# Kernel tuning notes

Hardware: AMD Instinct MI355X
Metric: run time of the kernel (lower is better)

The kernel has to match this reference:

```python
"""One inference step of a hybrid diffusion / flow-matching backbone (4 interleaved layers) for two request groups sharing the same weights.

Layer i uses token mixer (i mod 3): 0 = multi-head latent attention (DeepSeek-V3 style, low-rank KV, decoupled rotary key, QK-norm, 2-D axial rotary on latent tokens); 1 = Conformer convolution module; 2 = bidirectional Mamba-2 SSD (grouped heads, chunked scan). Every layer is followed by a SwiGLU FFN. Every sub-layer: pre-RMSNorm, adaLN shift/scale from SiLU(cond) through a per-layer linear map, gated residual. Context tokens use cond = c_ctx and read only context tokens; latent tokens use cond = c and read cached context + all latent tokens.

Inputs:
  x_prompt  (BATCH, SEQ, D_MODEL)          context tokens of new requests (group i)
  x_sample  (DEC_BATCH, DEC_SEQ, D_MODEL)  noisy latent tokens, grid width GRID_W (group ii)
  cache_ckv (DEC_BATCH, N_MLA, PAST_LEN, KV_LORA)   cached normalised compressed context KV latents
  cache_kpe (DEC_BATCH, N_MLA, PAST_LEN, QK_ROPE)   cached context decoupled rotary keys (no position)
  state_ssm (DEC_BATCH, N_SSD, 2, SSD_HEADS, SSD_HEADDIM, SSD_STATE)  final context scan states (fwd, bwd)
  c (DEC_BATCH, D_MODEL), c_ctx (D_MODEL,) conditioning vectors; then the weights.
Output tuple:
  (y_prompt (BATCH, SEQ, D_MODEL), y_sample (DEC_BATCH, DEC_SEQ, D_MODEL),
   new_ckv (BATCH, N_MLA, SEQ, KV_LORA), new_kpe (BATCH, N_MLA, SEQ, QK_ROPE),
   new_ssm (BATCH, N_SSD, 2, SSD_HEADS, SSD_HEADDIM, SSD_STATE))
"""
import jax, jax.numpy as jnp
from jax import lax
import numpy as np

D_MODEL = 1024
BATCH = 16
SEQ = 256
DEPTH = 4
DEC_BATCH = 4
DEC_SEQ = 1024
PAST_LEN = 256

GRID_W = 64
N_MIXERS = 3
N_MLA = (DEPTH + 2) // N_MIXERS
N_CONV = (DEPTH + 1) // N_MIXERS
N_SSD = DEPTH // N_MIXERS

MLA_HEADS = 16
QK_NOPE = 64
QK_ROPE = 32
QK_DIM = QK_NOPE + QK_ROPE
V_HEAD = 64
Q_LORA = 384
KV_LORA = 256
ROPE_AXIS = QK_ROPE // 2
ROPE_BASE = 10000.0
Q_BLOCK = 128

CONV_WIDTH = 31

SSD_INNER = 2 * D_MODEL
SSD_HEADDIM = 64
SSD_HEADS = SSD_INNER // SSD_HEADDIM
SSD_GROUPS = 4
SSD_STATE = 128
SSD_CONV = 5
SSD_CONV_DIM = SSD_INNER + 2 * SSD_GROUPS * SSD_STATE
SSD_IN_DIM = SSD_INNER + SSD_CONV_DIM + 2 * SSD_HEADS
CHUNK = 128

FFN_HIDDEN = ((8 * D_MODEL + 3 * 256 - 1) // (3 * 256)) * 256
EPS = 1e-6


def rmsnorm(x, g):
    x32 = x.astype(jnp.float32)
    y = x32 * lax.rsqrt(jnp.mean(x32 * x32, axis=-1, keepdims=True) + EPS)
    return (y * g.astype(jnp.float32)).astype(x.dtype)


def layernorm(x, g, b):
    x32 = x.astype(jnp.float32)
    xc = x32 - jnp.mean(x32, axis=-1, keepdims=True)
    y = xc * lax.rsqrt(jnp.mean(xc * xc, axis=-1, keepdims=True) + EPS)
    return (y * g.astype(jnp.float32) + b.astype(jnp.float32)).astype(x.dtype)


def adaln(cond, w, b):
    return jnp.split(jax.nn.silu(cond) @ w + b, 6, axis=-1)


def modulate(h, shift, scale):
    return h * (1 + scale) + shift


def swiglu(h, w_in, w_out):
    a, u = jnp.split(h @ w_in, 2, axis=-1)
    return (jax.nn.silu(a) * u) @ w_out


def axial_angles(n_tok):
    rows = n_tok // GRID_W
    row = jnp.repeat(jnp.arange(rows, dtype=jnp.float32), GRID_W)
    col = jnp.tile(jnp.arange(GRID_W, dtype=jnp.float32), rows)
    inv = ROPE_BASE ** (-jnp.arange(0, ROPE_AXIS, 2, dtype=jnp.float32) / ROPE_AXIS)
    return row[:, None] * inv, col[:, None] * inv


def rotate_half(x, ang):
    m = ang.shape[-1]
    cos = jnp.cos(ang)[:, None, :].astype(x.dtype)
    sin = jnp.sin(ang)[:, None, :].astype(x.dtype)
    x1, x2 = x[..., :m], x[..., m:]
    return jnp.concatenate([x1 * cos - x2 * sin, x2 * cos + x1 * sin], axis=-1)


def axial_rope(x, ang_r, ang_c):
    pe = x[..., QK_NOPE:]
    return jnp.concatenate([x[..., :QK_NOPE], rotate_half(pe[..., :ROPE_AXIS], ang_r),
                            rotate_half(pe[..., ROPE_AXIS:], ang_c)], axis=-1)


def attention(q, k, v):
    b, tq, h, dk = q.shape
    scale = dk ** -0.5
    qb = q.reshape(b, tq // Q_BLOCK, Q_BLOCK, h, dk).transpose(1, 0, 2, 3, 4)

    def block(qi):
        s = jnp.einsum('bqhd,bkhd->bhqk', qi, k).astype(jnp.float32) * scale
        p = jax.nn.softmax(s, axis=-1).astype(v.dtype)
        return jnp.einsum('bhqk,bkhd->bqhd', p, v)

    o = lax.map(block, qb)
    return o.transpose(1, 0, 2, 3, 4).reshape(b, tq, h, v.shape[-1])


def mla_queries(h, w_dq, g_q, w_uq, g_qn):
    b, t, _ = h.shape
    q = (rmsnorm(h @ w_dq, g_q) @ w_uq).reshape(b, t, MLA_HEADS, QK_DIM)
    return rmsnorm(q, g_qn)


def mla_kv_latent(h, w_dkv, g_kv):
    kv = h @ w_dkv
    return rmsnorm(kv[..., :KV_LORA], g_kv), kv[..., KV_LORA:]


def mla_keys_values(ckv, kpe, w_ukv, g_kn):
    b, s, _ = ckv.shape
    kv = (ckv @ w_ukv).reshape(b, s, MLA_HEADS, QK_NOPE + V_HEAD)
    k_pe = jnp.broadcast_to(kpe[:, :, None, :], (b, s, MLA_HEADS, QK_ROPE))
    k = jnp.concatenate([kv[..., :QK_NOPE], k_pe], axis=-1)
    return rmsnorm(k, g_kn), kv[..., QK_NOPE:]


def mla_output(q, k, v, w_o):
    b, t = q.shape[:2]
    return attention(q, k, v).reshape(b, t, MLA_HEADS * V_HEAD) @ w_o


def mla_context(h, w_dq, g_q, w_uq, w_dkv, g_kv, w_ukv, g_qn, g_kn, w_o):
    q = mla_queries(h, w_dq, g_q, w_uq, g_qn)
    ckv, kpe = mla_kv_latent(h, w_dkv, g_kv)
    k, v = mla_keys_values(ckv, kpe, w_ukv, g_kn)
    return mla_output(q, k, v, w_o), ckv, kpe


def mla_latent(h, ckv_ctx, kpe_ctx, ang_r, ang_c, w_dq, g_q, w_uq, w_dkv, g_kv, w_ukv, g_qn, g_kn, w_o):
    q = axial_rope(mla_queries(h, w_dq, g_q, w_uq, g_qn), ang_r, ang_c)
    ckv, kpe = mla_kv_latent(h, w_dkv, g_kv)
    k_l, v_l = mla_keys_values(ckv, kpe, w_ukv, g_kn)
    k_l = axial_rope(k_l, ang_r, ang_c)
    k_c, v_c = mla_keys_values(ckv_ctx, kpe_ctx, w_ukv, g_kn)
    k = jnp.concatenate([k_c, k_l], axis=1)
    v = jnp.concatenate([v_c, v_l], axis=1)
    return mla_output(q, k, v, w_o)


def depthwise_conv(x, w, b):
    pad = (w.shape[0] - 1) // 2
    y = lax.conv_general_dilated(x, w[:, None, :], window_strides=(1,), padding=[(pad, pad)],
                                 dimension_numbers=('NWC', 'WIO', 'NWC'),
                                 feature_group_count=x.shape[-1])
    return y + b


def conv_module(h, w_pw1, b_pw1, w_dw, b_dw, g_ln, b_ln, w_pw2, b_pw2):
    a, g = jnp.split(h @ w_pw1 + b_pw1, 2, axis=-1)
    u = a * jax.nn.sigmoid(g)
    u = jax.nn.silu(layernorm(depthwise_conv(u, w_dw, b_dw), g_ln, b_ln))
    return u @ w_pw2 + b_pw2


def ssd_scan(x, dt, a, bm, cm, d_skip, h0):
    '''Chunked SSD. x (b,L,H,P), dt (b,L,H) float32, a (H,) negative, bm/cm (b,L,G,N),
    d_skip (H,), h0 (b,H,P,N). Returns y (b,L,H,P) and final state (b,H,P,N).'''
    f32 = jnp.float32
    b, L, H, P = x.shape
    G, N = bm.shape[-2:]
    R = H // G
    nc = L // CHUNK
    xr = x.astype(f32).reshape(b, nc, CHUNK, G, R, P)
    dtr = dt.reshape(b, nc, CHUNK, G, R)
    br = bm.astype(f32).reshape(b, nc, CHUNK, G, N)
    cr = cm.astype(f32).reshape(b, nc, CHUNK, G, N)
    a_cum = jnp.cumsum(dtr * a.reshape(G, R), axis=2)
    xdt = xr * dtr[..., None]
    ac = jnp.moveaxis(a_cum, 2, -1)
    seg = ac[..., :, None] - ac[..., None, :]
    lower = jnp.tril(jnp.ones((CHUNK, CHUNK), dtype=bool))
    lmat = jnp.exp(jnp.where(lower, seg, -jnp.inf))
    cb = jnp.einsum('bcign,bcjgn->bcgij', cr, br)
    y_diag = jnp.einsum('bcgrij,bcjgrp->bcigrp', cb[:, :, :, None] * lmat, xdt)
    decay_in = jnp.exp(a_cum[:, :, -1:] - a_cum)
    states = jnp.einsum('bcjgn,bcjgrp->bcgrpn', br, xdt * decay_in[..., None])
    chunk_decay = jnp.exp(a_cum[:, :, -1])

    def step(hc, inp):
        st, dec = inp
        return hc * dec[..., None, None] + st, hc

    h_fin, h_prev = lax.scan(step, h0.astype(f32).reshape(b, G, R, P, N),
                             (jnp.moveaxis(states, 1, 0), jnp.moveaxis(chunk_decay, 1, 0)))
    h_prev = jnp.moveaxis(h_prev, 0, 1)
    y_off = jnp.einsum('bcign,bcgrpn->bcigrp', cr, h_prev) * jnp.exp(a_cum)[..., None]
    y = y_diag + y_off + xr * d_skip.astype(f32).reshape(G, R)[..., None]
    return y.reshape(b, L, H, P).astype(x.dtype), h_fin.reshape(b, H, P, N).astype(x.dtype)


def ssd_mixer(h, h0, w_in, w_conv, b_conv, dt_bias, a_log, d_skip, g_norm, w_out):
    b, t, _ = h.shape
    zxbcdt = h @ w_in
    z = zxbcdt[..., :SSD_INNER]
    xbc = jax.nn.silu(depthwise_conv(zxbcdt[..., SSD_INNER:SSD_INNER + SSD_CONV_DIM], w_conv, b_conv))
    dt_raw = zxbcdt[..., SSD_INNER + SSD_CONV_DIM:].reshape(b, t, 2, SSD_HEADS).astype(jnp.float32)
    gn = SSD_GROUPS * SSD_STATE
    x = xbc[..., :SSD_INNER].reshape(b, t, SSD_HEADS, SSD_HEADDIM)
    bm = xbc[..., SSD_INNER:SSD_INNER + gn].reshape(b, t, SSD_GROUPS, SSD_STATE)
    cm = xbc[..., SSD_INNER + gn:].reshape(b, t, SSD_GROUPS, SSD_STATE)
    dt = jax.nn.softplus(dt_raw + dt_bias.astype(jnp.float32))
    a = -jnp.exp(a_log.astype(jnp.float32))
    flip = lambda u: jnp.flip(u, axis=1)
    y_f, s_f = ssd_scan(x, dt[:, :, 0], a[0], bm, cm, d_skip[0], h0[:, 0])
    y_b, s_b = ssd_scan(flip(x), flip(dt[:, :, 1]), a[1], flip(bm), flip(cm), d_skip[1], h0[:, 1])
    y = (y_f + flip(y_b)).reshape(b, t, SSD_INNER)
    yz = (y * jax.nn.silu(z)).reshape(b, t, SSD_GROUPS, SSD_INNER // SSD_GROUPS)
    y = rmsnorm(yz, g_norm.reshape(SSD_GROUPS, SSD_INNER // SSD_GROUPS)).reshape(b, t, SSD_INNER)
    return y @ w_out, jnp.stack([s_f, s_b], axis=1)


def setup_inputs(seed: int = 0) -> dict:
    key = jax.random.key(seed)
    ks = iter(jax.random.split(key, 48))
    f32 = jnp.float32
    D = D_MODEL

    def nrm(shape, scale=1.0):
        return jax.random.normal(next(ks), shape, f32) * scale

    def gain(shape):
        return 1.0 + nrm(shape, 0.05)

    dt0 = jnp.exp(jax.random.uniform(next(ks), (N_SSD, 2, SSD_HEADS), f32,
                                     minval=np.log(0.001), maxval=np.log(0.1)))
    return {
        'x_prompt': nrm((BATCH, SEQ, D)),
        'x_sample': nrm((DEC_BATCH, DEC_SEQ, D)),
        'cache_ckv': nrm((DEC_BATCH, N_MLA, PAST_LEN, KV_LORA)),
        'cache_kpe': nrm((DEC_BATCH, N_MLA, PAST_LEN, QK_ROPE)),
        'state_ssm': nrm((DEC_BATCH, N_SSD, 2, SSD_HEADS, SSD_HEADDIM, SSD_STATE), 0.1),
        'c': nrm((DEC_BATCH, D)),
        'c_ctx': nrm((D,)),
        'w_ada': nrm((DEPTH, D, 6 * D), 0.5 * D ** -0.5),
        'b_ada': nrm((DEPTH, 6 * D), 0.02),
        'g_norm1': gain((DEPTH, D)),
        'g_norm2': gain((DEPTH, D)),
        'mla_w_dq': nrm((N_MLA, D, Q_LORA), D ** -0.5),
        'mla_g_q': gain((N_MLA, Q_LORA)),
        'mla_w_uq': nrm((N_MLA, Q_LORA, MLA_HEADS * QK_DIM), Q_LORA ** -0.5),
        'mla_w_dkv': nrm((N_MLA, D, KV_LORA + QK_ROPE), D ** -0.5),
        'mla_g_kv': gain((N_MLA, KV_LORA)),
        'mla_w_ukv': nrm((N_MLA, KV_LORA, MLA_HEADS * (QK_NOPE + V_HEAD)), KV_LORA ** -0.5),
        'mla_g_qn': gain((N_MLA, QK_DIM)),
        'mla_g_kn': gain((N_MLA, QK_DIM)),
        'mla_w_o': nrm((N_MLA, MLA_HEADS * V_HEAD, D), (MLA_HEADS * V_HEAD) ** -0.5),
        'cv_w_pw1': nrm((N_CONV, D, 2 * D), D ** -0.5),
        'cv_b_pw1': nrm((N_CONV, 2 * D), 0.02),
        'cv_w_dw': nrm((N_CONV, CONV_WIDTH, D), CONV_WIDTH ** -0.5),
        'cv_b_dw': nrm((N_CONV, D), 0.02),
        'cv_g_ln': gain((N_CONV, D)),
        'cv_b_ln': nrm((N_CONV, D), 0.02),
        'cv_w_pw2': nrm((N_CONV, D, D), D ** -0.5),
        'cv_b_pw2': nrm((N_CONV, D), 0.02),
        'ssd_w_in': nrm((N_SSD, D, SSD_IN_DIM), D ** -0.5),
        'ssd_w_conv': nrm((N_SSD, SSD_CONV, SSD_CONV_DIM), SSD_CONV ** -0.5),
        'ssd_b_conv': nrm((N_SSD, SSD_CONV_DIM), 0.02),
        'ssd_dt_bias': dt0 + jnp.log(-jnp.expm1(-dt0)),
        'ssd_a_log': jnp.log(jax.random.uniform(next(ks), (N_SSD, 2, SSD_HEADS), f32, minval=1.0, maxval=16.0)),
        'ssd_d': gain((N_SSD, 2, SSD_HEADS)),
        'ssd_g_norm': gain((N_SSD, SSD_INNER)),
        'ssd_w_out': nrm((N_SSD, SSD_INNER, D), SSD_INNER ** -0.5),
        'ffn_w_in': nrm((DEPTH, D, 2 * FFN_HIDDEN), D ** -0.5),
        'ffn_w_out': nrm((DEPTH, FFN_HIDDEN, D), FFN_HIDDEN ** -0.5),
    }


def reference(x_prompt, x_sample, cache_ckv, cache_kpe, state_ssm, c, c_ctx,
              w_ada, b_ada, g_norm1, g_norm2,
              mla_w_dq, mla_g_q, mla_w_uq, mla_w_dkv, mla_g_kv, mla_w_ukv, mla_g_qn, mla_g_kn, mla_w_o,
              cv_w_pw1, cv_b_pw1, cv_w_dw, cv_b_dw, cv_g_ln, cv_b_ln, cv_w_pw2, cv_b_pw2,
              ssd_w_in, ssd_w_conv, ssd_b_conv, ssd_dt_bias, ssd_a_log, ssd_d, ssd_g_norm, ssd_w_out,
              ffn_w_in, ffn_w_out):
    ang_r, ang_c = axial_angles(x_sample.shape[1])
    cond_ctx = c_ctx[None, None, :]
    cond_lat = c[:, None, :]
    xp, xs = x_prompt, x_sample
    ckv_list, kpe_list, ssm_list = [], [], []
    for i in range(DEPTH):
        kind, j = i % N_MIXERS, i // N_MIXERS
        p_sh1, p_sc1, p_g1, p_sh2, p_sc2, p_g2 = adaln(cond_ctx, w_ada[i], b_ada[i])
        s_sh1, s_sc1, s_g1, s_sh2, s_sc2, s_g2 = adaln(cond_lat, w_ada[i], b_ada[i])
        hp = modulate(rmsnorm(xp, g_norm1[i]), p_sh1, p_sc1)
        hs = modulate(rmsnorm(xs, g_norm1[i]), s_sh1, s_sc1)
        if kind == 0:
            mw = (mla_w_dq[j], mla_g_q[j], mla_w_uq[j], mla_w_dkv[j], mla_g_kv[j],
                  mla_w_ukv[j], mla_g_qn[j], mla_g_kn[j], mla_w_o[j])
            op, ckv, kpe = mla_context(hp, *mw)
            os_ = mla_latent(hs, cache_ckv[:, j], cache_kpe[:, j], ang_r, ang_c, *mw)
            ckv_list.append(ckv)
            kpe_list.append(kpe)
        elif kind == 1:
            cw = (cv_w_pw1[j], cv_b_pw1[j], cv_w_dw[j], cv_b_dw[j], cv_g_ln[j], cv_b_ln[j],
                  cv_w_pw2[j], cv_b_pw2[j])
            op = conv_module(hp, *cw)
            os_ = conv_module(hs, *cw)
        else:
            sw = (ssd_w_in[j], ssd_w_conv[j], ssd_b_conv[j], ssd_dt_bias[j], ssd_a_log[j],
                  ssd_d[j], ssd_g_norm[j], ssd_w_out[j])
            h0 = jnp.zeros((xp.shape[0], 2, SSD_HEADS, SSD_HEADDIM, SSD_STATE), xp.dtype)
            op, st = ssd_mixer(hp, h0, *sw)
            os_, _ = ssd_mixer(hs, state_ssm[:, j], *sw)
            ssm_list.append(st)
        xp = xp + p_g1 * op
        xs = xs + s_g1 * os_
        hp = modulate(rmsnorm(xp, g_norm2[i]), p_sh2, p_sc2)
        hs = modulate(rmsnorm(xs, g_norm2[i]), s_sh2, s_sc2)
        xp = xp + p_g2 * swiglu(hp, ffn_w_in[i], ffn_w_out[i])
        xs = xs + s_g2 * swiglu(hs, ffn_w_in[i], ffn_w_out[i])
    new_ckv = jnp.stack(ckv_list, axis=1)
    new_kpe = jnp.stack(kpe_list, axis=1)
    new_ssm = jnp.stack(ssm_list, axis=1)
    return (xp, xs, new_ckv, new_kpe, new_ssm)
```

## Files before the change

kernel.hip:

```cpp
#include <hip/hip_runtime.h>
#include <cstdint>
#include <cstdio>

constexpr int DM = 1024, T = 8192, TP = 4096;
constexpr int NCTX = 1024;
constexpr int QL = 384, KVL = 256, ROPE = 32, NOPE = 64, QKD = 96, VH = 64, NH = 16;
constexpr int FFH = 2816;
constexpr int SSI = 2048, SSH = 32, SSP = 64, SSN = 128, SSG = 4, SSCD = 3072, SSIN = 5184;
constexpr float EPS = 1e-6f;
constexpr size_t OUT_YP = 0, OUT_CKV = 8388608, OUT_KPE = 10485760, OUT_SSM = 10747904;

__device__ __forceinline__ int cond_of_row(int r) { return r < TP ? 0 : 1 + ((r - TP) >> 10); }
__device__ __forceinline__ void row_pos(int r, int& t, int& L) { if (r < TP) { t = r & 255; L = 256; } else { t = (r - TP) & 1023; L = 1024; } }
__device__ __forceinline__ float softplus_f(float x) { return fmaxf(x, 0.f) + log1pf(expf(-fabsf(x))); }

__device__ __forceinline__ float rope_inv(int i) { return i == 0 ? 1.f : i == 1 ? 0.31622776601683794f : i == 2 ? 0.1f : i == 3 ? 0.031622776601683794f : i == 4 ? 0.01f : i == 5 ? 0.0031622776601683794f : i == 6 ? 0.001f : 0.00031622776601683794f; }

__device__ __forceinline__ int olane() { int l; asm volatile("v_mbcnt_lo_u32_b32 %0, -1, 0\n\tv_mbcnt_hi_u32_b32 %0, -1, %0" : "=v"(l)); return l; }
__device__ __forceinline__ int obid() { int b = blockIdx.x; asm volatile("" : "+s"(b)); return b; }
namespace pg8 {
#define PG8_LAS __attribute__((address_space(3)))
typedef unsigned short bf16_t;
typedef short bf16x8 __attribute__((ext_vector_type(8)));
typedef float f32x4 __attribute__((ext_vector_type(4)));
typedef unsigned u32x4 __attribute__((ext_vector_type(4)));
constexpr int BM = 256, BK = 64, HALF = 128, HTB = HALF * BK * 2  , STAGE_BYTES = 8 * HTB, NXCD = 8, WGM = 8;

__host__ __device__ __forceinline__ int lds_byte(int r, int c) { const int st = (r >> 4) * 2 + (c >> 5), rr = r & 15, cc = c & 31, ob = rr * 64 + cc * 2; return st * 1024 + (ob ^ (((ob >> 9) & 1) << 5)); }
__host__ __device__ __forceinline__ void stage_rc(int b, int& R, int& C) { const int st = b / 1024, sb = b % 1024, swz = sb ^ (((sb >> 9) & 1) << 5); R = (st >> 1) * 16 + swz / 64; C = (st & 1) * 32 + (swz % 64) / 2; }
__host__ __device__ __forceinline__ int perm32(int rho) { const int n = rho >> 4, i = rho & 15; return 8 * (i >> 2) + 4 * n + (i & 3); }

struct Unit { int pm, pn; };
struct Gemm { const bf16_t* A; const bf16_t* Bt; int M, N, K; };

struct StaticOrder {
    int nM, nN, nwg, G, c;
    __host__ __device__ void init(int M, int N, int G_, int c_) { nM = M / BM; nN = N / BM; nwg = nM * nN; G = G_; c = c_; }
    __host__ __device__ bool next(int i, Unit& u) const {
        const long L = (long)i * G + c; if (L >= nwg) return false;
        int wgid = (int)L; { const int q = nwg / NXCD, r = nwg % NXCD, xcd = wgid % NXCD, off = wgid / NXCD; wgid = (xcd < r ? xcd * (q + 1) : r * (q + 1) + (xcd - r) * q) + off; }
        const int nig = WGM * nN, gid = wgid / nig, fm = gid * WGM, gsz = (nM - fm) < WGM ? (nM - fm) : WGM;
        u.pm = fm + ((wgid % nig) % gsz); u.pn = (wgid % nig) / gsz; return true;
    }
    __device__ __forceinline__ void a_ready(const Unit&) const {}
    __device__ __forceinline__ void done(const Unit&) const {}
};
__device__ __forceinline__ unsigned cvt_pk_bf16(float lo, float hi) { unsigned r; asm("v_cvt_pk_bf16_f32 %0, %1, %2" : "=v"(r) : "v"(lo), "v"(hi)); return r; }
typedef unsigned u32x2 __attribute__((ext_vector_type(2)));
#define PG8_GAS __attribute__((address_space(1)))
__device__ __forceinline__ void st16(void* p, u32x4 v) { *(PG8_GAS u32x4*)p = v; }
__device__ __forceinline__ void st16f(void* p, f32x4 v) { *(PG8_GAS f32x4*)p = v; }
__device__ __forceinline__ void st8(void* p, u32x2 v) { *(PG8_GAS u32x2*)p = v; }
__device__ __forceinline__ f32x4 ld16f(const float* p) { return *(const PG8_GAS f32x4*)p; }
__device__ __forceinline__ float ld4f(const float* p) { return *(const PG8_GAS float*)p; }
__device__ __forceinline__ float fast_sigmoid(float x) { return __builtin_amdgcn_rcpf(1.f + __builtin_amdgcn_exp2f(-1.4426950408889634f * x)); }
__device__ __forceinline__ unsigned cvt_pk_bf16_p(float lo, float hi) { unsigned r; asm("v_cvt_pk_bf16_f32 %0, %1, %2" : "=v"(r) : "v"(lo), "v"(hi)); return r; }
template <int MODE> __device__ __forceinline__ void glu8(const f32x4 a0, const f32x4 g0, const f32x4 a1, const f32x4 g1, f32x4& o0, f32x4& o1) {
    const f32x4 t0 = (MODE == 0 ? a0 : g0) * -1.4426950408889634f, t1 = (MODE == 0 ? a1 : g1) * -1.4426950408889634f;
    f32x4 e0, e1, r0, r1;
#pragma unroll
    for (int j = 0; j < 4; ++j) { e0[j] = __builtin_amdgcn_exp2f(t0[j]); e1[j] = __builtin_amdgcn_exp2f(t1[j]); }
    const f32x4 d0 = e0 + 1.f, d1 = e1 + 1.f;
#pragma unroll
    for (int j = 0; j < 4; ++j) { r0[j] = __builtin_amdgcn_rcpf(d0[j]); r1[j] = __builtin_amdgcn_rcpf(d1[j]); }
    if (MODE == 0) { o0 = a0 * g0 * r0; o1 = a1 * g1 * r1; } else { o0 = a0 * r0; o1 = a1 * r1; }
}

constexpr int SW_LD = 5632;
__device__ __forceinline__ int cond_of_pm(int pm) { return pm < 16 ? 0 : 1 + ((pm - 16) >> 2); }
__device__ __forceinline__ void stage_rstat_sw(const float* rstat, const float* sw, const Unit& u, int slot, int wid, int lane, PG8_LAS unsigned char* tabs) {
    PG8_LAS unsigned char* tab = tabs + slot * 2048;
    if (wid < 4) __builtin_amdgcn_global_load_lds((const unsigned*)(rstat + u.pm * BM + wid * 64 + lane), (PG8_LAS unsigned*)(tab + wid * 256), 4, 0, 0);
    else __builtin_amdgcn_global_load_lds((const unsigned*)(sw + (size_t)cond_of_pm(u.pm) * SW_LD + u.pn * BM + (wid - 4) * 64 + lane), (PG8_LAS unsigned*)(tab + 1024 + (wid - 4) * 256), 4, 0, 0);
}
template <int NBJ> struct EpiF32 {
    static constexpr bool PERM = false, AFTER_DRAIN = false, STAGE_IN = false;
    float* C; int ldc; const float* rstat; const float* sw;
    template <bool HN> __device__ __forceinline__ void body(const f32x4 (&acc)[2][2][4][2], const Unit& u, int wr, int wc) const {
        const int t_ = olane(), fr = t_ & 15, fq = t_ >> 4;
        const int row0 = u.pm * BM + wr * 64 + fr, col0 = u.pn * (HALF * NBJ) + wc * 32 + 4 * fq;
        float rs[2][4]; f32x4 s4[NBJ][2];
#pragma unroll
        for (int ai = 0; ai < 2; ++ai)
#pragma unroll
            for (int m = 0; m < 4; ++m) rs[ai][m] = HN ? ld4f(rstat + row0 + ai * HALF + m * 16) : 1.f;
#pragma unroll
        for (int bj = 0; bj < NBJ; ++bj)
#pragma unroll
            for (int n = 0; n < 2; ++n) s4[bj][n] = HN ? ld16f(sw + (size_t)cond_of_pm(u.pm) * SW_LD + col0 + bj * HALF + n * 16) : (f32x4){0.f, 0.f, 0.f, 0.f};
        if (HN) {
#pragma unroll
            for (int ai = 0; ai < 2; ++ai)
#pragma unroll
                for (int m = 0; m < 4; ++m) rs[ai][m] = __builtin_amdgcn_rsqf(rs[ai][m] * (1.f / 1024) + 1e-6f);
        }
#pragma unroll
        for (int ai = 0; ai < 2; ++ai)
#pragma unroll
            for (int m = 0; m < 4; ++m) { float* rowp = C + (size_t)(row0 + ai * HALF + m * 16) * ldc + col0;
#pragma unroll
                for (int bj = 0; bj < NBJ; ++bj)
#pragma unroll
                    for (int n = 0; n < 2; ++n) { f32x4 v = acc[ai][bj][m][n]; if (HN) v = v * rs[ai][m] + s4[bj][n]; st16f(rowp + bj * HALF + n * 16, v); } }
    }
    __device__ __forceinline__ void operator()(const f32x4 (&acc)[2][2][4][2], const Unit& u, int wr_, int wc_, int fr_, int fq_, const PG8_LAS unsigned char* tab) const {
        (void)fr_; (void)fq_; (void)tab;
        if (rstat) body<true>(acc, u, wr_, wc_); else body<false>(acc, u, wr_, wc_);
    }
};
struct EpiBf16P {
    static constexpr bool PERM = true, AFTER_DRAIN = false, STAGE_IN = false;
    bf16_t* O; int ldc;
    __device__ __forceinline__ void operator()(const f32x4 (&acc)[2][2][4][2], const Unit& u, int wr_, int wc_, int fr_, int fq_, const PG8_LAS unsigned char* tab) const {
        const int t_ = olane(), wr = wr_, wc = wc_, fr = t_ & 15, fq = t_ >> 4; (void)fr_; (void)fq_; (void)tab;
        const int row0 = u.pm * BM + wr * 64 + fr, col0 = u.pn * BM + wc * 32 + 8 * fq;
#pragma unroll
        for (int ai = 0; ai < 2; ++ai)
#pragma unroll
            for (int m = 0; m < 4; ++m) { bf16_t* rowp = O + (size_t)(row0 + ai * HALF + m * 16) * ldc + col0;
#pragma unroll
                for (int bj = 0; bj < 2; ++bj) { const f32x4 v0 = acc[ai][bj][m][0], v1 = acc[ai][bj][m][1]; u32x4 w;
                    w.x = cvt_pk_bf16(v0[0], v0[1]); w.y = cvt_pk_bf16(v0[2], v0[3]); w.z = cvt_pk_bf16(v1[0], v1[1]); w.w = cvt_pk_bf16(v1[2], v1[3]);
                    st16(rowp + bj * HALF, w); } }
    }
};
struct EpiSsdIn {
    static constexpr bool PERM = true, AFTER_DRAIN = false, STAGE_IN = true;
    bf16_t* Z; bf16_t* XP; float* DT; const float* rstat; const float* sw;
    __device__ __forceinline__ void stage_in(const Unit& u, int slot, int wid, int lane, PG8_LAS unsigned char* tabs) const { stage_rstat_sw(rstat, sw, u, slot, wid, lane, tabs); }
    __device__ __forceinline__ void operator()(const f32x4 (&acc)[2][2][4][2], const Unit& u, int wr_, int wc_, int fr_, int fq_, const PG8_LAS unsigned char* tab) const {
        const int t_ = olane(), wr = wr_, wc = wc_, fr = t_ & 15, fq = t_ >> 4; (void)fr_; (void)fq_;
        const int row0 = u.pm * BM + wr * 64 + fr;
        const PG8_LAS float* trs = (const PG8_LAS float*)tab + wr * 64 + fr; const PG8_LAS float* swp = (const PG8_LAS float*)(tab + 1024) + wc * 32 + 8 * fq;
        if (u.pn < 20) {
            bf16_t* base = u.pn < 8 ? Z : XP; const int ld = u.pn < 8 ? 2048 : 3072, colt = (u.pn < 8 ? u.pn : u.pn - 8) * BM, col0 = colt + wc * 32 + 8 * fq;
#pragma unroll
            for (int ai = 0; ai < 2; ++ai)
#pragma unroll
                for (int m = 0; m < 4; ++m) { bf16_t* rowp = base + (size_t)(row0 + ai * HALF + m * 16) * ld + col0;
                    const float rs = __builtin_amdgcn_rsqf(trs[ai * HALF + m * 16] * (1.f / 1024) + 1e-6f);
#pragma unroll
                    for (int bj = 0; bj < 2; ++bj) { const f32x4 v0 = acc[ai][bj][m][0] * rs + *(const PG8_LAS f32x4*)(swp + bj * HALF), v1 = acc[ai][bj][m][1] * rs + *(const PG8_LAS f32x4*)(swp + bj * HALF + 4); u32x4 w;
                        w.x = cvt_pk_bf16(v0[0], v0[1]); w.y = cvt_pk_bf16(v0[2], v0[3]); w.z = cvt_pk_bf16(v1[0], v1[1]); w.w = cvt_pk_bf16(v1[2], v1[3]);
                        st16(rowp + bj * HALF, w); } }
        } else if (wc < 2) {
#pragma unroll
            for (int ai = 0; ai < 2; ++ai)
#pragma unroll
                for (int m = 0; m < 4; ++m) { float* rp = DT + (size_t)(row0 + ai * HALF + m * 16) * 64 + wc * 32 + 8 * fq;
                    const float rs = __builtin_amdgcn_rsqf(trs[ai * HALF + m * 16] * (1.f / 1024) + 1e-6f);
                    st16f(rp, acc[ai][0][m][0] * rs + *(const PG8_LAS f32x4*)swp); st16f(rp + 4, acc[ai][0][m][1] * rs + *(const PG8_LAS f32x4*)(swp + 4)); }
        }
    }
};
template <int MODE> struct EpiGlu {
    static constexpr bool PERM = false, AFTER_DRAIN = false, STAGE_IN = true;
    bf16_t* O; int ldo; const float* bias; int H; const float* rstat; const float* sw;
    __device__ __forceinline__ void stage_in(const Unit& u, int slot, int wid, int lane, PG8_LAS unsigned char* tabs) const { stage_rstat_sw(rstat, sw, u, slot, wid, lane, tabs); }
    __device__ __forceinline__ void operator()(const f32x4 (&acc)[2][2][4][2], const Unit& u, int wr_, int wc_, int fr_, int fq_, const PG8_LAS unsigned char* tab) const {
        const int t_ = olane(), wr = wr_, wc = wc_, fr = t_ & 15, fq = t_ >> 4; (void)fr_; (void)fq_;
        const int row0 = u.pm * BM + wr * 64 + fr;
        float rs[2][4];
#pragma unroll
        for (int ai = 0; ai < 2; ++ai)
#pragma unroll
            for (int m = 0; m < 4; ++m) rs[ai][m] = ((const PG8_LAS float*)tab)[ai * HALF + wr * 64 + m * 16 + fr];
#pragma unroll
        for (int ai = 0; ai < 2; ++ai)
#pragma unroll
            for (int m = 0; m < 4; ++m) rs[ai][m] = __builtin_amdgcn_rsqf(rs[ai][m] * (1.f / 1024) + 1e-6f);
        const unsigned ldb = (unsigned)ldo * 2u;
        unsigned char* Ob = (unsigned char*)O;
        const int f0 = 128 * u.pn + 32 * wc + 8 * fq;
        f32x4 ba[2], bu[2];
#pragma unroll
        for (int bj = 0; bj < 2; ++bj) {
            ba[bj] = (f32x4){0.f, 0.f, 0.f, 0.f}; bu[bj] = ba[bj];
            if (MODE == 1) { ba[bj] = ld16f(bias + f0 + 4 * bj); bu[bj] = ld16f(bias + H + f0 + 4 * bj); }
            const PG8_LAS float* swp = (const PG8_LAS float*)(tab + 1024) + bj * HALF + wc * 32 + 4 * fq; ba[bj] += *(const PG8_LAS f32x4*)swp; bu[bj] += *(const PG8_LAS f32x4*)(swp + 16);
        }
        const unsigned ob = (unsigned)row0 * ldb + (unsigned)f0 * 2u;
#pragma unroll
        for (int ai = 0; ai < 2; ++ai)
#pragma unroll
            for (int m = 0; m < 4; ++m) {
                const f32x4 a0 = acc[ai][0][m][0] * rs[ai][m] + ba[0], g0 = acc[ai][0][m][1] * rs[ai][m] + bu[0];
                const f32x4 a1 = acc[ai][1][m][0] * rs[ai][m] + ba[1], g1 = acc[ai][1][m][1] * rs[ai][m] + bu[1];
                f32x4 o0, o1; glu8<MODE>(a0, g0, a1, g1, o0, o1);
                u32x4 w; w.x = cvt_pk_bf16_p(o0[0], o0[1]); w.y = cvt_pk_bf16_p(o0[2], o0[3]); w.z = cvt_pk_bf16_p(o1[0], o1[1]); w.w = cvt_pk_bf16_p(o1[2], o1[3]);
                st16(Ob + (size_t)(ob + (unsigned)(ai * HALF + m * 16) * ldb), w); }
    }
};
template <int NBJ> struct EpiResid {
    static constexpr bool PERM = true, AFTER_DRAIN = false, STAGE_IN = false;
    const float* xlo; const float* xhi; float* xout; const float* mods_l; int g_off; const float* bias;
    bf16_t* XG; const float* GT; float* stat;
    template <bool HX> __device__ __forceinline__ void body(const f32x4 (&acc)[2][2][4][2], const Unit& u, int wr, int wc) const {
        const int t_ = olane(), fr = t_ & 15, fq = t_ >> 4;
        const int cond = u.pm < 16 ? 0 : 1 + ((u.pm - 16) >> 2);
        const float* gate = mods_l + (size_t)cond * 6144 + g_off; const unsigned char* xin = (const unsigned char*)(u.pm < 16 ? xlo : xhi);
        const int row0 = u.pm * BM + wr * 64 + fr, col0 = u.pn * (HALF * NBJ) + wc * 32 + 8 * fq;
        const unsigned ob = (unsigned)row0 * 4096u + (unsigned)col0 * 4u;
        f32x4 xo[NBJ][2][2][4];
#pragma unroll
        for (int bj = 0; bj < NBJ; ++bj)
#pragma unroll
            for (int n = 0; n < 2; ++n)
#pragma unroll
                for (int ai = 0; ai < 2; ++ai)
#pragma unroll
                    for (int m = 0; m < 4; ++m) xo[bj][n][ai][m] = ld16f((const float*)(xin + (size_t)(ob + (unsigned)((bj * HALF + n * 4) * 4 + (ai * HALF + m * 16) * 4096))));
        const float* gt = HX ? GT + (size_t)cond * 1024 : nullptr;
        f32x4 g4[NBJ][2], b4[NBJ][2], G4[NBJ][2];
#pragma unroll
        for (int bj = 0; bj < NBJ; ++bj)
#pragma unroll
            for (int n = 0; n < 2; ++n) { const int c = col0 + bj * HALF + n * 4; g4[bj][n] = ld16f(gate + c);
                b4[bj][n] = (f32x4){0.f, 0.f, 0.f, 0.f}; if (bias) b4[bj][n] = ld16f(bias + c);
                G4[bj][n] = (f32x4){0.f, 0.f, 0.f, 0.f}; if (HX) G4[bj][n] = ld16f(gt + c); }
        float ss[2][4];
#pragma unroll
        for (int ai = 0; ai < 2; ++ai)
#pragma unroll
            for (int m = 0; m < 4; ++m) ss[ai][m] = 0.f;
        unsigned char* xo_ = (unsigned char*)xout; unsigned char* xg_ = (unsigned char*)XG;
#pragma unroll
        for (int bj = 0; bj < NBJ; ++bj)
#pragma unroll
            for (int ai = 0; ai < 2; ++ai)
#pragma unroll
                for (int m = 0; m < 4; ++m) { const unsigned off = ob + (unsigned)(bj * HALF * 4 + (ai * HALF + m * 16) * 4096);
                    const f32x4 x0 = xo[bj][0][ai][m] + g4[bj][0] * (acc[ai][bj][m][0] + b4[bj][0]), x1 = xo[bj][1][ai][m] + g4[bj][1] * (acc[ai][bj][m][1] + b4[bj][1]);
                    st16f(xo_ + (size_t)off, x0); st16f(xo_ + (size_t)(off + 16u), x1);
                    if (HX) { const f32x4 y0 = x0 * G4[bj][0], y1 = x1 * G4[bj][1]; u32x4 w;
                        w.x = cvt_pk_bf16_p(y0[0], y0[1]); w.y = cvt_pk_bf16_p(y0[2], y0[3]); w.z = cvt_pk_bf16_p(y1[0], y1[1]); w.w = cvt_pk_bf16_p(y1[2], y1[3]); st16(xg_ + (size_t)(off >> 1), w);
                        const f32x4 q = x0 * x0 + x1 * x1; ss[ai][m] += (q[0] + q[1]) + (q[2] + q[3]); } }
        if (HX) {
#pragma unroll
            for (int ai = 0; ai < 2; ++ai)
#pragma unroll
                for (int m = 0; m < 4; ++m) { float s = ss[ai][m];
                    s += __builtin_bit_cast(float, __builtin_amdgcn_ds_bpermute((t_ ^ 16) << 2, __builtin_bit_cast(int, s)));
                    s += __builtin_bit_cast(float, __builtin_amdgcn_ds_bpermute((t_ ^ 32) << 2, __builtin_bit_cast(int, s)));
                    if (fq == 0) atomicAdd(stat + row0 + ai * HALF + m * 16, s); }
        }
    }
    __device__ __forceinline__ void operator()(const f32x4 (&acc)[2][2][4][2], const Unit& u, int wr_, int wc_, int fr_, int fq_, const PG8_LAS unsigned char* tab) const {
        (void)fr_; (void)fq_; (void)tab;
        if (XG) body<true>(acc, u, wr_, wc_); else body<false>(acc, u, wr_, wc_);
    }
};
template <class Epi, class Sched, bool ALIGN_EPI = false, bool SP2 = false, bool HALFN = false>
__device__ __forceinline__ void gemm_phase(PG8_LAS unsigned char* lds, const Gemm g, const Sched& S, const Epi& E, const int wave_in) {
    const int tid = wave_in * 64 + olane(), wid = __builtin_amdgcn_readfirstlane(tid >> 6), lane = tid & 63, wr = wid >> 2, wc = wid & 3, fr = lane & 15, fq = lane >> 4;
    const int K = g.K, nt = K / BK;
    unsigned voffA[2], voffB[2];
#pragma unroll
    for (int i = 0; i < 2; ++i) { int R, C; stage_rc(tid * 16 + i * 8192, R, C); const int Rb = Epi::PERM ? ((R & ~31) + perm32(R & 31)) : R;
        voffA[i] = (unsigned)(R * K + C) * 2u; voffB[i] = (unsigned)(Rb * K + C) * 2u; }
    const size_t kstep = (size_t)(BK * 2);
    const size_t hstep = (size_t)HALF * K * 2;
    const size_t tstep = 2 * hstep;
    const size_t bstep = HALFN ? hstep : tstep;
    static_assert(!HALFN || SP2, "HALFN is written for the SP2 loop only");
    const unsigned ldsw = (unsigned)wid * 1024u;
    const int aoff = lds_byte(wr * 64 + fr, fq * 8), boff = lds_byte(wc * 32 + fr, fq * 8);
#define PG8_SA(b, h) (((b) * 2 + (h)) * HTB)
#define PG8_SB(b, h) ((4 + (b) * 2 + (h)) * HTB)
#define PG8_STAGE(bufoff, gbase, voff) do { _Pragma("unroll") for (int _i = 0; _i < 2; ++_i) \
        __builtin_amdgcn_global_load_lds((const unsigned*)((const char*)(gbase) + (voff)[_i]), (PG8_LAS unsigned*)(lds + (bufoff) + ldsw + _i * 8192), 16, 0, 0); } while (0)
#define PG8_LDA(dst, b, h) do { _Pragma("unroll") for (int m = 0; m < 4; ++m) _Pragma("unroll") for (int k = 0; k < 2; ++k) dst[m][k] = *(const PG8_LAS bf16x8*)(lds + PG8_SA(b, h) + aoff + m * 2048 + k * 1024); } while (0)
#define PG8_LDB(dst, b, h) do { _Pragma("unroll") for (int n = 0; n < 2; ++n) _Pragma("unroll") for (int k = 0; k < 2; ++k) dst[n][k] = *(const PG8_LAS bf16x8*)(lds + PG8_SB(b, h) + boff + n * 2048 + k * 1024); } while (0)
#define PG8_MMA(ai, bj, At, Bt) do { __builtin_amdgcn_s_setprio(1); _Pragma("unroll") for (int m = 0; m < 4; ++m) _Pragma("unroll") for (int n = 0; n < 2; ++n) _Pragma("unroll") for (int k = 0; k < 2; ++k) \
        acc[ai][bj][m][n] = __builtin_amdgcn_mfma_f32_16x16x32_bf16(Bt[n][k], At[m][k], acc[ai][bj][m][n], 0, 0, 0); __builtin_amdgcn_s_setprio(0); } while (0)
#define PG8_WAIT_V(n) asm volatile("s_waitcnt vmcnt(" #n ")" ::: "memory")
#define PG8_WAIT_L(n) asm volatile("s_waitcnt lgkmcnt(" #n ")" ::: "memory")
#define PG8_BAR __builtin_amdgcn_s_barrier()
#define PG8_SCHED __builtin_amdgcn_sched_barrier(0)
    Unit cur, nxt; int ui = 0;
    if (!S.next(0, cur)) return;
    f32x4 acc[2][2][4][2];
#pragma unroll
    for (int a = 0; a < 2; ++a)
#pragma unroll
        for (int b = 0; b < 2; ++b)
#pragma unroll
            for (int m = 0; m < 4; ++m)
#pragma unroll
                for (int n = 0; n < 2; ++n) acc[a][b][m][n] = (f32x4){0.f, 0.f, 0.f, 0.f};
    bf16x8 At[4][2], B0[2][2], B1[2][2];
    const char* cA = (const char*)g.A + (size_t)cur.pm * tstep; const char* cB = (const char*)g.Bt + (size_t)cur.pn * bstep;
    S.a_ready(cur);
    if constexpr (Epi::STAGE_IN) E.stage_in(cur, 0, wid, lane, lds + STAGE_BYTES);
    if constexpr (HALFN) {
        PG8_STAGE(PG8_SB(0, 0), cB, voffB); PG8_STAGE(PG8_SA(0, 0), cA, voffA); PG8_STAGE(PG8_SA(0, 1), cA + hstep, voffA);
        if (wr == 1) PG8_BAR;
        PG8_WAIT_V(2); PG8_BAR;
        PG8_STAGE(PG8_SB(1, 0), cB + kstep, voffB); PG8_STAGE(PG8_SA(1, 0), cA + kstep, voffA);
        PG8_WAIT_V(4); PG8_BAR;
    } else if constexpr (SP2) {
        PG8_STAGE(PG8_SB(0, 0), cB, voffB); PG8_STAGE(PG8_SB(0, 1), cB + hstep, voffB); PG8_STAGE(PG8_SA(0, 0), cA, voffA); PG8_STAGE(PG8_SA(0, 1), cA + hstep, voffA);
        if (wr == 1) PG8_BAR;
        PG8_WAIT_V(2); PG8_BAR;
        PG8_STAGE(PG8_SB(1, 0), cB + kstep, voffB); PG8_STAGE(PG8_SA(1, 0), cA + kstep, voffA); PG8_STAGE(PG8_SB(1, 1), cB + hstep + kstep, voffB);
        PG8_WAIT_V(6); PG8_BAR;
    } else {
        PG8_STAGE(PG8_SB(0, 0), cB, voffB); PG8_STAGE(PG8_SA(0, 0), cA, voffA); PG8_STAGE(PG8_SB(0, 1), cB + hstep, voffB); PG8_STAGE(PG8_SA(0, 1), cA + hstep, voffA);
        if (wr == 1) PG8_BAR;
        PG8_WAIT_V(4); PG8_BAR;
        PG8_STAGE(PG8_SB(1, 0), cB + kstep, voffB); PG8_STAGE(PG8_SA(1, 0), cA + kstep, voffA); PG8_STAGE(PG8_SB(1, 1), cB + hstep + kstep, voffB);
        PG8_WAIT_V(6); PG8_BAR;
    }
    for (;;) {
        const bool has_next = S.next(ui + 1, nxt);
        const char* nA = has_next ? (const char*)g.A + (size_t)nxt.pm * tstep : cA; const char* nB = has_next ? (const char*)g.Bt + (size_t)nxt.pn * bstep : cB;
        for (int t = 0; t < nt; t += 2) {
            const bool last = (t == nt - 2);
            const char* a1 = cA + (size_t)(t + 1) * kstep;
            const char* a2 = last ? nA : cA + (size_t)(t + 2) * kstep; const char* b2 = last ? nB : cB + (size_t)(t + 2) * kstep;
            const char* a3 = a2 + kstep; const char* b3 = b2 + kstep;
            if (last && has_next) S.a_ready(nxt);
            if constexpr (Epi::STAGE_IN) { if (last && has_next) E.stage_in(nxt, (ui + 1) & 1, wid, lane, lds + STAGE_BYTES); }
            if constexpr (HALFN) {
            PG8_LDB(B0, 0, 0); PG8_SCHED; PG8_LDA(At, 0, 0); PG8_STAGE(PG8_SA(1, 1), a1 + hstep, voffA);
            PG8_WAIT_V(6); PG8_WAIT_L(0); PG8_BAR; PG8_MMA(0, 0, At, B0); PG8_BAR; PG8_SCHED;
            PG8_LDA(At, 0, 1); PG8_STAGE(PG8_SB(0, 0), b2, voffB); PG8_STAGE(PG8_SA(0, 0), a2, voffA);
            PG8_WAIT_V(6); PG8_WAIT_L(0); PG8_BAR; PG8_MMA(1, 0, At, B0); PG8_BAR; PG8_SCHED;
            PG8_LDB(B0, 1, 0); PG8_SCHED; PG8_LDA(At, 1, 0); PG8_STAGE(PG8_SA(0, 1), a2 + hstep, voffA);
            PG8_WAIT_V(6); PG8_WAIT_L(0); PG8_BAR; PG8_MMA(0, 0, At, B0); PG8_BAR; PG8_SCHED;
            PG8_LDA(At, 1, 1); PG8_STAGE(PG8_SB(1, 0), b3, voffB); PG8_STAGE(PG8_SA(1, 0), a3, voffA);
            PG8_WAIT_V(6); PG8_WAIT_L(0); PG8_BAR; PG8_MMA(1, 0, At, B0); PG8_BAR; PG8_SCHED;
            } else if constexpr (SP2) {
            PG8_LDB(B0, 0, 0); PG8_LDB(B1, 0, 1); PG8_SCHED; PG8_LDA(At, 0, 0); PG8_STAGE(PG8_SA(1, 1), a1 + hstep, voffA);
            PG8_WAIT_V(8); PG8_WAIT_L(0); PG8_BAR; PG8_MMA(0, 0, At, B0); PG8_MMA(0, 1, At, B1); PG8_BAR; PG8_SCHED;
            PG8_LDA(At, 0, 1); PG8_STAGE(PG8_SB(0, 0), b2, voffB); PG8_STAGE(PG8_SB(0, 1), b2 + hstep, voffB); PG8_STAGE(PG8_SA(0, 0), a2, voffA);
            PG8_WAIT_V(8); PG8_WAIT_L(0); PG8_BAR; PG8_MMA(1, 0, At, B0); PG8_MMA(1, 1, At, B1); PG8_BAR; PG8_SCHED;
            PG8_LDB(B0, 1, 0); PG8_LDB(B1, 1, 1); PG8_SCHED; PG8_LDA(At, 1, 0); PG8_STAGE(PG8_SA(0, 1), a2 + hstep, voffA);
            PG8_WAIT_V(8); PG8_WAIT_L(0); PG8_BAR; PG8_MMA(0, 0, At, B0); PG8_MMA(0, 1, At, B1); PG8_BAR; PG8_SCHED;
            PG8_LDA(At, 1, 1); PG8_STAGE(PG8_SB(1, 0), b3, voffB); PG8_STAGE(PG8_SB(1, 1), b3 + hstep, voffB); PG8_STAGE(PG8_SA(1, 0), a3, voffA);
            PG8_WAIT_V(8); PG8_WAIT_L(0); PG8_BAR; PG8_MMA(1, 0, At, B0); PG8_MMA(1, 1, At, B1); PG8_BAR; PG8_SCHED;
            } else {
            PG8_LDB(B0, 0, 0); PG8_SCHED; PG8_LDA(At, 0, 0); PG8_STAGE(PG8_SA(1, 1), a1 + hstep, voffA);
            PG8_WAIT_L(8); PG8_BAR; PG8_WAIT_L(0); PG8_MMA(0, 0, At, B0); PG8_BAR; PG8_SCHED;
            PG8_LDB(B1, 0, 1); PG8_STAGE(PG8_SB(0, 0), b2, voffB);
            PG8_BAR; PG8_WAIT_L(0); PG8_MMA(0, 1, At, B1); PG8_BAR;
            PG8_LDA(At, 0, 1); PG8_STAGE(PG8_SA(0, 0), a2, voffA);
            PG8_BAR; PG8_WAIT_L(0); PG8_MMA(1, 0, At, B0); PG8_BAR; PG8_SCHED;
            PG8_STAGE(PG8_SB(0, 1), b2 + hstep, voffB);
            PG8_WAIT_V(6); PG8_BAR; PG8_MMA(1, 1, At, B1); PG8_BAR;
            PG8_LDB(B0, 1, 0); PG8_SCHED; PG8_LDA(At, 1, 0); PG8_STAGE(PG8_SA(0, 1), a2 + hstep, voffA);
            PG8_WAIT_L(8); PG8_BAR; PG8_WAIT_L(0); PG8_MMA(0, 0, At, B0); PG8_BAR; PG8_SCHED;
            PG8_LDB(B1, 1, 1); PG8_STAGE(PG8_SB(1, 0), b3, voffB);
            PG8_BAR; PG8_WAIT_L(0); PG8_MMA(0, 1, At, B1); PG8_BAR;
            PG8_LDA(At, 1, 1); PG8_STAGE(PG8_SA(1, 0), a3, voffA);
            PG8_BAR; PG8_WAIT_L(0); PG8_MMA(1, 0, At, B0); PG8_BAR; PG8_SCHED;
            PG8_STAGE(PG8_SB(1, 1), b3 + hstep, voffB);
            PG8_WAIT_V(6); PG8_BAR; PG8_MMA(1, 1, At, B1); PG8_BAR;
            }
        }
        if constexpr (ALIGN_EPI) { if (wr == 0) PG8_BAR; }
        if constexpr (!Epi::AFTER_DRAIN) { E(acc, cur, wr, wc, fr, fq, lds + STAGE_BYTES + (ui & 1) * 2048); S.done(cur); }
        if (!has_next) break;
#pragma unroll
        for (int a = 0; a < 2; ++a)
#pragma unroll
            for (int b = 0; b < 2; ++b)
#pragma unroll
                for (int m = 0; m < 4; ++m)
#pragma unroll
                    for (int n = 0; n < 2; ++n) acc[a][b][m][n] = (f32x4){0.f, 0.f, 0.f, 0.f};
        cur = nxt; cA = nA; cB = nB; ++ui;
        if constexpr (ALIGN_EPI) { if (wr == 1) PG8_BAR; }
    }
    PG8_WAIT_V(0);
    if constexpr (!ALIGN_EPI) { if (wr == 0) PG8_BAR; }
    PG8_BAR;
    if constexpr (Epi::AFTER_DRAIN) { E.fused(acc, cur, wr, wc, fr, fq, lds, wid, lane); S.done(cur); }
#undef PG8_SA
#undef PG8_SB
#undef PG8_STAGE
#undef PG8_LDA
#undef PG8_LDB
#undef PG8_MMA
#undef PG8_WAIT_V
#undef PG8_WAIT_L
#undef PG8_BAR
#undef PG8_SCHED
}
}
constexpr int NWAVES = 8, NTHR = 512;
constexpr size_t MiB = 1u << 20;
constexpr size_t WS_CTL = 0, CTL_ZERO_BYTES = 1 * MiB;
constexpr size_t WS_MODS = 256 * 1024;
constexpr size_t WS_STAT = 768 * 1024;
constexpr size_t WS_SW = 372 * MiB, WS_GT = 374 * MiB;
constexpr size_t WS_ROPE = 1 * MiB;
constexpr size_t WS_W = 2 * MiB;
constexpr size_t W_MLA = WS_W, MLA_WB = 5898240;
constexpr size_t MW_CAT = 0, MW_UQ = 1572864, MW_UKV = 2752512, MW_O = 3801088;
constexpr size_t W_CV1 = WS_W + 2 * MLA_WB, W_CV2 = W_CV1 + 4 * MiB;
constexpr size_t W_SSI = W_CV2 + 2 * MiB, W_SSO = W_SSI + 11010048;
constexpr size_t W_FF = W_SSO + 4 * MiB, FF_WB = 17301504, FW_IN = 0, FW_OUT = 11534336;
static_assert(W_FF + 4 * FF_WB <= 102 * MiB, "weights region");
constexpr size_t WS_H = 102 * MiB;
constexpr size_t WS_CKV = 118 * MiB, CKV_B = (size_t)(T + NCTX) * KVL * 2;
constexpr size_t WS_AR = 128 * MiB;
constexpr size_t A_LAT = WS_AR, A_QN = A_LAT + 24 * MiB, A_QRAW = A_QN + 6 * MiB, A_KVRAW = A_QRAW + 24 * MiB, A_QB = A_KVRAW + 36 * MiB, A_KB = A_QB + 24 * MiB, A_AO = A_KB + 27 * MiB;
constexpr size_t A_U = WS_AR, A_V = A_U + 16 * MiB;
constexpr size_t A_Z = WS_AR, A_XPRE = A_Z + 32 * MiB, A_DTRAW = A_XPRE + 48 * MiB, A_XBC = A_DTRAW + 2 * MiB, A_DT = A_XBC + 48 * MiB, A_Y = A_DT + 2 * MiB, A_YN = A_XPRE, A_ACUM = A_Y + 64 * MiB;
constexpr size_t A_ACT = WS_AR + 200 * MiB;
static_assert(A_AO + 16 * MiB <= A_ACT && A_ACUM + 2 * MiB <= A_ACT && A_ACT + 44 * MiB <= 384 * MiB, "arena map");
constexpr int CW_BAR = 4096;
constexpr int LDS_BYTES = 163840, RING_BYTES = 131072, MISC_OFF = 163840 - 256, PTAB_OFF_C = MISC_OFF - 512;

#define GAS __attribute__((address_space(1)))
#define LAS __attribute__((address_space(3)))
typedef unsigned short bf16;
typedef unsigned v4u __attribute__((ext_vector_type(4)));
typedef unsigned v2u __attribute__((ext_vector_type(2)));
typedef float v4f __attribute__((ext_vector_type(4)));
typedef float v2f __attribute__((ext_vector_type(2)));
typedef GAS unsigned gu32;
#define LDS_WAIT() asm volatile("s_waitcnt lgkmcnt(0)" ::: "memory")
#define LDS_BARRIER() do { asm volatile("s_waitcnt lgkmcnt(0)" ::: "memory"); __builtin_amdgcn_s_barrier(); asm volatile("" ::: "memory"); } while (0)
#define VM_WAIT() asm volatile("s_waitcnt vmcnt(0)" ::: "memory")
__device__ __forceinline__ unsigned f2bf(float f) { unsigned u = __builtin_bit_cast(unsigned, f); return (u + 0x7fffu + ((u >> 16) & 1u)) >> 16; }
__device__ __forceinline__ unsigned pk2(float lo, float hi) { unsigned r; asm("v_cvt_pk_bf16_f32 %0, %1, %2" : "=v"(r) : "v"(lo), "v"(hi)); return r; }
__device__ __forceinline__ float fast_sig(float x) { return __builtin_amdgcn_rcpf(1.f + __builtin_amdgcn_exp2f(-1.4426950408889634f * x)); }
__device__ __forceinline__ float bflo(unsigned u) { return __builtin_bit_cast(float, u << 16); }
__device__ __forceinline__ float bfhi(unsigned u) { return __builtin_bit_cast(float, u & 0xffff0000u); }
__device__ __forceinline__ float bf2f(bf16 b) { return __builtin_bit_cast(float, (unsigned)b << 16); }

#define XB_TMO      128
#define XB_XCNT(j)  (256  + 64 * (j))
#define XB_XSUB(j)  (1280 + 64 * (j))
#define XB_XGEN(j)  (2304 + 64 * (j))
#define XB_TOP      3328
#define XB_TOPGEN   3392
#define XCD_BAR_WORDS 3456
#define XB_SPIN_CAP (1u << 18)

__device__ __forceinline__ unsigned xb_ld(unsigned* p)              { return __hip_atomic_load(p, __ATOMIC_RELAXED, __HIP_MEMORY_SCOPE_AGENT); }
__device__ __forceinline__ unsigned xb_add(unsigned* p, unsigned v) { return __hip_atomic_fetch_add(p, v, __ATOMIC_RELAXED, __HIP_MEMORY_SCOPE_AGENT); }
__device__ __forceinline__ unsigned xb_xcc_id() { return (unsigned)__builtin_amdgcn_s_getreg((3 << 11) | 20) & 0xFu; }
#define XB_SPIN(cond, bar) do { unsigned _sp = 0; while (cond) { __builtin_amdgcn_s_sleep(1); \
    if ((++_sp & 255u) == 0u) { if (xb_ld(&(bar)[XB_TMO])) break; if (_sp > XB_SPIN_CAP) { atomicAdd(&(bar)[XB_TMO], 1u); break; } } } } while (0)

struct XcdBarrier {
    unsigned* bar; unsigned x;
    volatile LAS unsigned* st;
};

__device__ __forceinline__ XcdBarrier xcd_barrier_post(unsigned* bar, volatile LAS unsigned* st) {
    XcdBarrier b; b.bar = bar; b.x = xb_xcc_id(); b.st = st;
    if (threadIdx.x == 0) (void)xb_add(&bar[XB_XCNT(b.x)], 1u);
    return b;
}
__device__ __forceinline__ void xcd_barrier_complete(unsigned* bar, unsigned x, unsigned& nloc, unsigned& nx) {
    const unsigned G = gridDim.x * gridDim.y * gridDim.z;
    unsigned sum, cnt, mine, sp = 0u;
    for (;;) {
        sum = 0u; cnt = 0u; mine = 0u;
#pragma unroll
        for (unsigned j = 0; j < 16; j += 8) {
            unsigned c[8]; const unsigned* p = bar + XB_XCNT(j);
            asm volatile("global_load_dword %0, %8, off sc1\n\tglobal_load_dword %1, %8, off offset:256 sc1\n\tglobal_load_dword %2, %8, off offset:512 sc1\n\tglobal_load_dword %3, %8, off offset:768 sc1\n\t"
                         "global_load_dword %4, %8, off offset:1024 sc1\n\tglobal_load_dword %5, %8, off offset:1280 sc1\n\tglobal_load_dword %6, %8, off offset:1536 sc1\n\tglobal_load_dword %7, %8, off offset:1792 sc1\n\t"
                         "s_waitcnt vmcnt(0)"
                         : "=&v"(c[0]), "=&v"(c[1]), "=&v"(c[2]), "=&v"(c[3]), "=&v"(c[4]), "=&v"(c[5]), "=&v"(c[6]), "=&v"(c[7]) : "v"(p) : "memory");
#pragma unroll
            for (unsigned i = 0; i < 8; ++i) { sum += c[i]; cnt += (c[i] > 0u) ? 1u : 0u; mine = (j + i == x) ? c[i] : mine; } }
        if (sum == G) break;
        __builtin_amdgcn_s_sleep(1);
        if ((++sp & 255u) == 0u) { if (xb_ld(&bar[XB_TMO])) break; if (sp > XB_SPIN_CAP) { atomicAdd(&bar[XB_TMO], 1u); break; } }
    }
    nloc = mine > 0u ? mine : 1u; nx = cnt > 0u ? cnt : 1u;
}

__device__ __forceinline__ void xcd_barrier(const XcdBarrier& b) {
    asm volatile("s_waitcnt vmcnt(0)" ::: "memory");
    __syncthreads();
    if (threadIdx.x == 0) {
        unsigned* bar = b.bar;
        __builtin_amdgcn_s_waitcnt(0);
        unsigned nloc = b.st[0], nx = b.st[1];
        if (nloc == 0u) { xcd_barrier_complete(bar, b.x, nloc, nx); b.st[0] = nloc; b.st[1] = nx; }
        const unsigned old = xb_add(&bar[XB_XSUB(b.x)], 1u);
        const unsigned gen = old / nloc;
        if (old + 1u == (gen + 1u) * nloc) {
            __builtin_amdgcn_fence(__ATOMIC_RELEASE, "agent");
            asm volatile("s_waitcnt vmcnt(0)" ::: "memory");
            const unsigned og = xb_add(&bar[XB_TOP], 1u);
            const unsigned tg = og / nx;
            if (og + 1u == (tg + 1u) * nx) xb_add(&bar[XB_TOPGEN], 1u);
            else XB_SPIN(xb_ld(&bar[XB_TOPGEN]) == tg, bar);
            __builtin_amdgcn_fence(__ATOMIC_ACQUIRE, "agent");
            xb_add(&bar[XB_XGEN(b.x)], 1u);
            asm volatile("s_waitcnt vmcnt(0)" ::: "memory");
        } else {
            XB_SPIN(xb_ld(&bar[XB_XGEN(b.x)]) == gen, bar);
            __builtin_amdgcn_fence(__ATOMIC_ACQUIRE, "agent");
            asm volatile("s_waitcnt vmcnt(0)" ::: "memory");
        }
    }
    __syncthreads();
}

struct Frame {
    LAS unsigned char* lds; int tid, lane, wave, vcu, G, gw, NGW, bx;
    volatile LAS unsigned* PT;
};
constexpr int PT_OUT = 38, PT_WS = 39;
__device__ __forceinline__ const float* ldp(volatile LAS unsigned* PT, int k) {
    const unsigned lo = __builtin_amdgcn_readfirstlane(PT[2 * k]), hi = __builtin_amdgcn_readfirstlane(PT[2 * k + 1]);
    return (const float*)(((unsigned long long)hi << 32) | lo);
}
#define INP(k) ldp(F.PT, (k))
#define WSP ((unsigned char*)ldp(F.PT, PT_WS))
#define OUTP ((float*)ldp(F.PT, PT_OUT))
enum InIdx { I_XP = 0, I_XS, I_CCKV, I_CKPE, I_SSM, I_C, I_CCTX, I_WADA, I_BADA, I_GN1, I_GN2, I_WDQ, I_GQ, I_WUQ, I_WDKV, I_GKV, I_WUKV, I_GQN, I_GKN, I_WO,
             I_CVW1, I_CVB1, I_CVWD, I_CVBD, I_CVGL, I_CVBL, I_CVW2, I_CVB2, I_SSWI, I_SSWC, I_SSBC, I_SSDTB, I_SSAL, I_SSD, I_SSGN, I_SSWO, I_FFWI, I_FFWO };
__device__ __forceinline__ float shx(float v, int lane, int o) { return __builtin_bit_cast(float, __builtin_amdgcn_ds_bpermute((lane ^ o) << 2, __builtin_bit_cast(int, v))); }
__device__ __forceinline__ float wsum(float v, int lane) {
#pragma unroll
    for (int o = 1; o < 64; o <<= 1) v += shx(v, lane, o);
    return v;
}
constexpr float QSCALE = 0.10206207261596577f * 1.4426950408889634f;

struct P0Item { const float* W; bf16* WT; int K, N, mode, H, roff, k0, n0; };
__device__ __forceinline__ void p0_item_load(const P0Item& J, int lane, v4f (&t)[8]) {
#pragma unroll
    for (int i = 0; i < 8; ++i) t[i] = *(const GAS v4f*)(J.W + (size_t)(J.k0 + 8 * i + (lane >> 3)) * J.N + J.n0 + 4 * (lane & 7));
}
__device__ __forceinline__ void p0_item_finish(const P0Item& J, int lane, const v4f (&t)[8], LAS float* scr) {
#pragma unroll
    for (int i = 0; i < 8; ++i) { LAS float* d = scr + (8 * i + (lane >> 3)) * 33 + 4 * (lane & 7); d[0] = t[i].x; d[1] = t[i].y; d[2] = t[i].z; d[3] = t[i].w; }
    LDS_WAIT(); asm volatile("" ::: "memory");
    const int c = lane & 7;
#pragma unroll
    for (int j = 0; j < 4; ++j) { const int n = (lane >> 3) + 8 * j, col = J.n0 + n; const LAS float* s = scr + (8 * c) * 33 + n;
        int drow;
        if (J.mode == 0) drow = J.roff + col;
        else { const int f = col < J.H ? col : col - J.H; drow = 256 * (f >> 7) + 128 * ((f >> 2) & 1) + 32 * ((f >> 5) & 3) + (col < J.H ? 0 : 16) + 4 * ((f >> 3) & 3) + (f & 3); }
        v4u o; o.x = pk2(s[0 * 33], s[1 * 33]); o.y = pk2(s[2 * 33], s[3 * 33]); o.z = pk2(s[4 * 33], s[5 * 33]); o.w = pk2(s[6 * 33], s[7 * 33]);
        *(GAS v4u*)(J.WT + (size_t)drow * J.K + J.k0 + 8 * c) = o; }
    LDS_WAIT(); asm volatile("" ::: "memory");
}
__device__ __forceinline__ void p0_job(int q, int& inp, size_t& soff, int& K, int& N, size_t& doff, int& mode, int& H, int& roff) {
    mode = 0; H = 0; roff = 0; soff = 0;
    if (q < 10) { const int j = q / 5, t = q % 5; const size_t wb = W_MLA + (size_t)j * MLA_WB;
        if (t == 0) { inp = I_WDQ; soff = (size_t)j * 1024 * 384; K = 1024; N = 384; doff = wb + MW_CAT; }
        else if (t == 1) { inp = I_WDKV; soff = (size_t)j * 1024 * 288; K = 1024; N = 288; doff = wb + MW_CAT; roff = 384; }
        else if (t == 2) { inp = I_WUQ; soff = (size_t)j * 384 * 1536; K = 384; N = 1536; doff = wb + MW_UQ; }
        else if (t == 3) { inp = I_WUKV; soff = (size_t)j * 256 * 2048; K = 256; N = 2048; doff = wb + MW_UKV; }
        else { inp = I_WO; soff = (size_t)j * 1024 * 1024; K = 1024; N = 1024; doff = wb + MW_O; } }
    else if (q == 10) { inp = I_CVW1; K = 1024; N = 2048; doff = W_CV1; mode = 1; H = 1024; }
    else if (q == 11) { inp = I_CVW2; K = 1024; N = 1024; doff = W_CV2; }
    else if (q == 12) { inp = I_SSWI; K = 1024; N = 5184; doff = W_SSI; }
    else if (q == 13) { inp = I_SSWO; K = 2048; N = 1024; doff = W_SSO; }
    else { const int l = (q - 14) >> 1, t = (q - 14) & 1;
        if (t == 0) { inp = I_FFWI; soff = (size_t)l * 1024 * 5632; K = 1024; N = 5632; doff = W_FF + (size_t)l * FF_WB + FW_IN; mode = 1; H = 2816; }
        else { inp = I_FFWO; soff = (size_t)l * 2816 * 1024; K = 2816; N = 1024; doff = W_FF + (size_t)l * FF_WB + FW_OUT; } }
}
constexpr int P0_NITEMS = 2 * ((1024 / 64) * (384 / 32) + (1024 / 64) * (288 / 32) + (384 / 64) * (1536 / 32) + (256 / 64) * (2048 / 32) + (1024 / 64) * (1024 / 32))
                        + (1024 / 64) * (2048 / 32) + (1024 / 64) * (1024 / 32) + (1024 / 64) * (5184 / 32) + (2048 / 64) * (1024 / 32)
                        + 4 * ((1024 / 64) * (5632 / 32) + (2816 / 64) * (1024 / 32));
__device__ __forceinline__ void p0_prologue(Frame& F) {
    unsigned char* ws = WSP;
    LAS float* s = (LAS float*)F.lds;
    for (int i = F.tid; i < 5 * 1024; i += NTHR) { const int cc = i >> 10, k = i & 1023; const float v = cc == 0 ? INP(I_CCTX)[k] : INP(I_C)[(cc - 1) * 1024 + k]; s[i] = v / (1.f + expf(-v)); }
    __syncthreads();
    float* mods = (float*)(ws + WS_MODS);
    for (int it = F.bx; it < 192; it += F.G) {
        const int l = it / 48, r = it % 48, cb = r / 16, ks = r % 16, n = cb * 2048 + 4 * F.tid;
        const float* W = INP(I_WADA) + (size_t)l * 1024 * 6144 + (size_t)(ks * 64) * 6144 + n;
        v4f acc[5];
#pragma unroll
        for (int cc = 0; cc < 5; ++cc) acc[cc] = (v4f){0.f, 0.f, 0.f, 0.f};
#pragma unroll 1
        for (int kb = 0; kb < 64; kb += 16) {
            v4f wv[16];
#pragma unroll
            for (int k = 0; k < 16; ++k) wv[k] = *(const GAS v4f*)(W + (size_t)(kb + k) * 6144);
#pragma unroll
            for (int k = 0; k < 16; ++k)
#pragma unroll
                for (int cc = 0; cc < 5; ++cc) acc[cc] += wv[k] * s[cc * 1024 + ks * 64 + kb + k];
        }
        LAS float* tbl = s + 5 * 1024;
        __syncthreads();
#pragma unroll
        for (int cc = 0; cc < 5; ++cc) *(LAS v4f*)(tbl + cc * 2048 + 4 * F.tid) = acc[cc];
        __syncthreads();
        const float* bp = INP(I_BADA) + l * 6144 + cb * 2048;
#pragma unroll
        for (int q = 0; q < 4; ++q) { const int col = q * 512 + F.tid; const float bb = ks == 0 ? bp[col] : 0.f;
#pragma unroll
            for (int cc = 0; cc < 5; ++cc) atomicAdd(&mods[((size_t)l * 5 + cc) * 6144 + cb * 2048 + col], tbl[cc * 2048 + col] + bb); }
    }
    __syncthreads();
    LAS float* scr = (LAS float*)(F.lds + F.wave * 8448);
    for (int it = F.gw; it < P0_NITEMS; it += 2 * F.NGW) {
        P0Item J[2]; bool have1 = it + F.NGW < P0_NITEMS;
#pragma unroll
        for (int e = 0; e < 2; ++e) {
            int r = e == 0 ? it : (have1 ? it + F.NGW : it), inp = 0, K = 64, N = 32, mode = 0, H = 0, roff = 0; size_t soff = 0, doff = 0;
#pragma unroll 1
            for (int q = 0; q < 22; ++q) { p0_job(q, inp, soff, K, N, doff, mode, H, roff); const int ni = (K / 64) * (N / 32); if (r < ni) break; r -= ni; }
            const int nblk = N / 32;
            J[e].W = INP(inp) + soff; J[e].WT = (bf16*)(ws + doff); J[e].K = K; J[e].N = N; J[e].mode = mode; J[e].H = H; J[e].roff = roff; J[e].k0 = 64 * (r / nblk); J[e].n0 = 32 * (r % nblk);
        }
        v4f t0[8], t1[8];
        p0_item_load(J[0], F.lane, t0); p0_item_load(J[1], F.lane, t1);
        p0_item_finish(J[0], F.lane, t0, scr);
        if (have1) p0_item_finish(J[1], F.lane, t1, scr);
    }
    for (int it = F.gw; it < 384; it += F.NGW) {
        bf16* rowp = it < 192 ? (bf16*)(ws + W_MLA + (it / 96) * MLA_WB + MW_CAT) + (size_t)(672 + it % 96) * 1024 : (bf16*)(ws + W_SSI) + (size_t)(5184 + it - 192) * 1024;
        const v4u z = {0u, 0u, 0u, 0u}; ((GAS v4u*)rowp)[F.lane] = z; ((GAS v4u*)rowp)[64 + F.lane] = z;
    }
    for (int it = F.gw; it < 2048; it += F.NGW) {
        const int j = it >> 10, rr = it & 1023, b = rr >> 8, sq = rr & 255;
        const v4f v = ((const GAS v4f*)(INP(I_CCKV) + (((size_t)b * 2 + j) * 256 + sq) * 256))[F.lane];
        v2u o; o.x = pk2(v.x, v.y); o.y = pk2(v.z, v.w);
        ((GAS v2u*)((bf16*)(ws + WS_CKV + j * CKV_B) + (size_t)(T + rr) * 256))[F.lane] = o;
    }
    if (F.bx == 0) for (int i = F.tid; i < 640; i += NTHR) { const int pos = i >> 3, fi = i & 7; const float p = (float)(pos < 16 ? pos : pos - 16);
        const float a = p * rope_inv(fi); float* tab = (float*)(ws + WS_ROPE); tab[2 * i] = cosf(a); tab[2 * i + 1] = sinf(a); }
}

__device__ __forceinline__ void rp_normmod(Frame& F, const float* xlo, const float* xhi, const float* g, const float* mods_l, int sh_off, int sc_off, bf16* h) {
    for (int base = F.gw; base < T; base += 4 * F.NGW) {
        v4f v[4][4]; float ss[4]; int rows[4];
#pragma unroll
        for (int k = 0; k < 4; ++k) { const int row = base + k * F.NGW; rows[k] = row < T ? row : base;
            const GAS v4f* xr = (const GAS v4f*)((rows[k] < TP ? xlo : xhi) + (size_t)rows[k] * 1024) + F.lane;
#pragma unroll
            for (int j = 0; j < 4; ++j) v[k][j] = xr[64 * j]; }
#pragma unroll
        for (int k = 0; k < 4; ++k) { float s = 0.f;
#pragma unroll
            for (int j = 0; j < 4; ++j) s += (v[k][j].x * v[k][j].x + v[k][j].y * v[k][j].y) + (v[k][j].z * v[k][j].z + v[k][j].w * v[k][j].w);
            ss[k] = s; }
#pragma unroll
        for (int o = 1; o < 64; o <<= 1) {
#pragma unroll
            for (int k = 0; k < 4; ++k) ss[k] += shx(ss[k], F.lane, o); }
#pragma unroll
        for (int j = 0; j < 4; ++j) { const int c = 4 * F.lane + 256 * j; const v4f g4 = *(const GAS v4f*)(g + c);
#pragma unroll
            for (int k = 0; k < 4; ++k) { const float r = rsqrtf(ss[k] * (1.f / 1024) + EPS); const float* m = mods_l + (size_t)cond_of_row(rows[k]) * 6144;
                const v4f sc = *(const GAS v4f*)(m + sc_off + c), sh = *(const GAS v4f*)(m + sh_off + c);
                const v4f o = v[k][j] * r * g4 * (sc + 1.f) + sh; v2u w; w.x = pk2(o.x, o.y); w.y = pk2(o.z, o.w);
                *(GAS v2u*)(h + (size_t)rows[k] * 1024 + c) = w; } }
    }
}
__device__ __forceinline__ void rp_mla_fin1(Frame& F, const float* lat, const float* gq, const float* gkv, bf16* qn, bf16* ckv, float* out, int j) {
    for (int row = F.gw; row < T; row += F.NGW) {
        const float* lr = lat + (size_t)row * 768;
        v2f q[3]; float ss = 0.f;
#pragma unroll
        for (int i = 0; i < 3; ++i) { q[i] = *(const GAS v2f*)(lr + 2 * F.lane + 128 * i); ss += q[i].x * q[i].x + q[i].y * q[i].y; }
        float r = rsqrtf(wsum(ss, F.lane) * (1.f / 384) + EPS);
#pragma unroll
        for (int i = 0; i < 3; ++i) { const int c = 2 * F.lane + 128 * i; *(GAS unsigned*)(qn + (size_t)row * 384 + c) = pk2(q[i].x * r * gq[c], q[i].y * r * gq[c + 1]); }
        v2f k[2]; ss = 0.f;
#pragma unroll
        for (int i = 0; i < 2; ++i) { k[i] = *(const GAS v2f*)(lr + 384 + 2 * F.lane + 128 * i); ss += k[i].x * k[i].x + k[i].y * k[i].y; }
        r = rsqrtf(wsum(ss, F.lane) * (1.f / 256) + EPS);
#pragma unroll
        for (int i = 0; i < 2; ++i) { const int c = 2 * F.lane + 128 * i; const float c0 = k[i].x * r * gkv[c], c1 = k[i].y * r * gkv[c + 1];
            *(GAS unsigned*)(ckv + (size_t)row * 256 + c) = pk2(c0, c1);
            if (row < TP) { v2f o; o.x = c0; o.y = c1; *(GAS v2f*)(out + OUT_CKV + (((size_t)(row >> 8) * 2 + j) * 256 + (row & 255)) * 256 + c) = o; } }
        if (row < TP && F.lane < 32) out[OUT_KPE + (((size_t)(row >> 8) * 2 + j) * 256 + (row & 255)) * 32 + F.lane] = lr[640 + F.lane];
    }
}
__device__ __forceinline__ void rope32_tab(float* pe, int t, const float* tab) {
    const v2f* tr = (const v2f*)tab + (t >> 6) * 8; const v2f* tc = (const v2f*)tab + (16 + (t & 63)) * 8;
#pragma unroll
    for (int i = 0; i < 8; ++i) {
        v2f cs = tr[i]; float x1 = pe[i], x2 = pe[i + 8]; pe[i] = x1 * cs.x - x2 * cs.y; pe[i + 8] = x2 * cs.x + x1 * cs.y;
        cs = tc[i]; x1 = pe[16 + i]; x2 = pe[24 + i]; pe[16 + i] = x1 * cs.x - x2 * cs.y; pe[24 + i] = x2 * cs.x + x1 * cs.y;
    }
}
__device__ __forceinline__ void ld8(const bf16* p, float* d) { const v4u w = *(const GAS v4u*)p; d[0] = bflo(w.x); d[1] = bfhi(w.x); d[2] = bflo(w.y); d[3] = bfhi(w.y); d[4] = bflo(w.z); d[5] = bfhi(w.z); d[6] = bflo(w.w); d[7] = bfhi(w.w); }
__device__ __forceinline__ void st8(bf16* p, const float* d) { v4u w; w.x = pk2(d[0], d[1]); w.y = pk2(d[2], d[3]); w.z = pk2(d[4], d[5]); w.w = pk2(d[6], d[7]); *(GAS v4u*)p = w; }
__device__ __forceinline__ void rp_tables(Frame& F) {
    unsigned char* ws = WSP; const float* mods = (const float*)(ws + WS_MODS); float* GTb = (float*)(ws + WS_GT); float* SWb = (float*)(ws + WS_SW);
    for (int idx = F.bx * NTHR + F.tid; idx < 8 * 5 * 1024; idx += F.G * NTHR) {
        const int s = idx / 5120, r = idx % 5120, c = r >> 10, k = r & 1023, layer = s >> 1;
        const float g = (s & 1) ? INP(I_GN2)[layer * 1024 + k] : INP(I_GN1)[layer * 1024 + k];
        GTb[idx] = g * (1.f + mods[((size_t)layer * 5 + c) * 6144 + ((s & 1) ? 4096 : 1024) + k]);
    }
    constexpr int NR1 = 5632, NR2 = 2048, NR4 = 5376, NR6 = 768;
    constexpr int TOT = 4 * NR1 + NR2 + NR4 + NR6;
    for (int it = F.gw; it < TOT / 4; it += F.NGW) {
        int s, n; const bf16* Wt; const int i4 = 4 * it;
        if (i4 < 4 * NR1) { const int l = i4 / NR1; n = i4 % NR1; s = 2 * l + 1; Wt = (const bf16*)(ws + W_FF + (size_t)l * FF_WB + FW_IN); }
        else if (i4 < 4 * NR1 + NR2) { n = i4 - 4 * NR1; s = 2; Wt = (const bf16*)(ws + W_CV1); }
        else if (i4 < 4 * NR1 + NR2 + NR4) { n = i4 - 4 * NR1 - NR2; s = 4; Wt = (const bf16*)(ws + W_SSI); }
        else { n = i4 - 4 * NR1 - NR2 - NR4; s = 6; Wt = (const bf16*)(ws + W_MLA + MLA_WB + MW_CAT); }
        const int layer = s >> 1, shoff = (s & 1) ? 3072 : 0;
        v4u wr[4][2];
#pragma unroll
        for (int r = 0; r < 4; ++r) { wr[r][0] = *(const GAS v4u*)(Wt + (size_t)(n + r) * 1024 + 16 * F.lane); wr[r][1] = *(const GAS v4u*)(Wt + (size_t)(n + r) * 1024 + 16 * F.lane + 8); }
        float acc[4][5];
#pragma unroll
        for (int r = 0; r < 4; ++r)
#pragma unroll
            for (int c = 0; c < 5; ++c) acc[r][c] = 0.f;
#pragma unroll
        for (int c = 0; c < 5; ++c) { const float* sp = mods + ((size_t)layer * 5 + c) * 6144 + shoff + 16 * F.lane;
            const v4f s0 = *(const GAS v4f*)sp, s1 = *(const GAS v4f*)(sp + 4), s2 = *(const GAS v4f*)(sp + 8), s3 = *(const GAS v4f*)(sp + 12);
#pragma unroll
            for (int r = 0; r < 4; ++r) { const v4u a = wr[r][0], b2 = wr[r][1];
                acc[r][c] = (s0.x * bflo(a.x) + s0.y * bfhi(a.x) + s0.z * bflo(a.y) + s0.w * bfhi(a.y)) + (s1.x * bflo(a.z) + s1.y * bfhi(a.z) + s1.z * bflo(a.w) + s1.w * bfhi(a.w))
                          + (s2.x * bflo(b2.x) + s2.y * bfhi(b2.x) + s2.z * bflo(b2.y) + s2.w * bfhi(b2.y)) + (s3.x * bflo(b2.z) + s3.y * bfhi(b2.z) + s3.z * bflo(b2.w) + s3.w * bfhi(b2.w)); } }
#pragma unroll
        for (int o = 1; o < 64; o <<= 1) {
#pragma unroll
            for (int r = 0; r < 4; ++r)
#pragma unroll
                for (int c = 0; c < 5; ++c) acc[r][c] += shx(acc[r][c], F.lane, o); }
        if (F.lane < 20) { const int r = F.lane / 5, c = F.lane % 5; float v = 0.f;
#pragma unroll
            for (int rr = 0; rr < 4; ++rr)
#pragma unroll
                for (int cc = 0; cc < 5; ++cc) v = (rr == r && cc == c) ? acc[rr][cc] : v;
            SWb[((size_t)s * 5 + c) * 5632 + n + r] = v; }
    }
}
__device__ __forceinline__ void rp_mla_fin2(Frame& F, const bf16* qraw, const bf16* kvraw, const float* lat, const float* ckpe_j, const float* gqn, const float* gkn, const float* tab, bf16* Q, bf16* K) {
    for (int idx = F.bx * NTHR + F.tid; idx < T * 32; idx += F.G * NTHR) {
        const int row = idx >> 5, hd = (idx >> 1) & 15, hf = idx & 1; const bool latent = row >= TP; const int tl = (row - TP) & 1023;
        float v[48]; float ss = 0.f;
#pragma unroll
        for (int i = 0; i < 6; ++i) ld8(qraw + (size_t)row * 1536 + hd * 96 + hf * 48 + 8 * i, v + 8 * i);
#pragma unroll
        for (int d = 0; d < 48; ++d) ss += v[d] * v[d];
        ss += shx(ss, F.lane, 1);
        const float r = rsqrtf(ss * (1.f / 96) + EPS) * QSCALE;
#pragma unroll
        for (int d = 0; d < 48; ++d) v[d] = v[d] * r * gqn[hf * 48 + d];
        if (latent && hf) rope32_tab(v + 16, tl, tab);
#pragma unroll
        for (int i = 0; i < 6; ++i) st8(Q + ((size_t)row * 16 + hd) * 96 + hf * 48 + 8 * i, v + 8 * i);
    }
    asm volatile("" ::: "memory");
    for (int idx = F.bx * NTHR + F.tid; idx < (T + NCTX) * 32; idx += F.G * NTHR) {
        const int row = idx >> 5, hd = (idx >> 1) & 15, hf = idx & 1; const bool latent = row >= TP && row < T; const int tl = (row - TP) & 1023;
        float v[48]; float ss = 0.f;
        if (hf == 0) {
#pragma unroll
            for (int i = 0; i < 6; ++i) ld8(kvraw + (size_t)row * 2048 + hd * 128 + 8 * i, v + 8 * i);
        } else {
#pragma unroll
            for (int i = 0; i < 2; ++i) ld8(kvraw + (size_t)row * 2048 + hd * 128 + 48 + 8 * i, v + 8 * i);
            const float* kp = row < T ? lat + (size_t)row * 768 + 640 : ckpe_j + ((size_t)((row - T) >> 8) * 2 * 256 + ((row - T) & 255)) * 32;
#pragma unroll
            for (int i = 0; i < 8; ++i) { const v4f p4 = *(const GAS v4f*)(kp + 4 * i); v[16 + 4 * i] = p4.x; v[17 + 4 * i] = p4.y; v[18 + 4 * i] = p4.z; v[19 + 4 * i] = p4.w; }
        }
#pragma unroll
        for (int d = 0; d < 48; ++d) ss += v[d] * v[d];
        ss += shx(ss, F.lane, 1);
        const float r = rsqrtf(ss * (1.f / 96) + EPS);
#pragma unroll
        for (int d = 0; d < 48; ++d) v[d] = v[d] * r * gkn[hf * 48 + d];
        if (latent && hf) rope32_tab(v + 16, tl, tab);
#pragma unroll
        for (int i = 0; i < 6; ++i) st8(K + ((size_t)row * 16 + hd) * 96 + hf * 48 + 8 * i, v + 8 * i);
    }
}
__device__ __forceinline__ void rp_dwconv(Frame& F, const bf16* u, const float* wdw, const float* bdw, const float* gln, const float* bln, bf16* vout) {
    LAS float* red = (LAS float*)F.lds;
    const int c = 2 * F.tid;
    for (int it = F.vcu; it < T / 16; it += F.G) {
        const int row0 = 16 * it; int t0, L; row_pos(row0, t0, L);
        v2f w[31];
#pragma unroll
        for (int k = 0; k < 31; ++k) w[k] = *(const GAS v2f*)(wdw + k * 1024 + c);
        const v2f bb = *(const GAS v2f*)(bdw + c);
        unsigned pk[46];
#pragma unroll
        for (int rr = 0; rr < 46; ++rr) { const int tt = t0 - 15 + rr; const bool ok = tt >= 0 && tt < L;
            pk[rr] = *(const GAS unsigned*)(u + (size_t)(ok ? row0 - 15 + rr : row0) * 1024 + c); }
        __builtin_amdgcn_sched_barrier(0);
#pragma unroll
        for (int rr = 0; rr < 46; ++rr) { const int tt = t0 - 15 + rr; pk[rr] = (tt >= 0 && tt < L) ? pk[rr] : 0u; }
        v2f yy[16];
#pragma unroll
        for (int r = 0; r < 16; ++r) yy[r] = bb;
#pragma unroll
        for (int rr = 0; rr < 46; ++rr) {
            const v2f x = (v2f){bflo(pk[rr]), bfhi(pk[rr])};
#pragma unroll
            for (int r = 0; r < 16; ++r) { const int k = rr - r; if (k >= 0 && k < 31) yy[r] += x * w[k]; }
        }
        float y0[16], y1[16];
#pragma unroll
        for (int r = 0; r < 16; ++r) { y0[r] = yy[r].x; y1[r] = yy[r].y; }
        float s[16];
#pragma unroll
        for (int r = 0; r < 16; ++r) s[r] = y0[r] + y1[r];
#pragma unroll
        for (int o = 1; o < 64; o <<= 1) {
#pragma unroll
            for (int r = 0; r < 16; ++r) s[r] += shx(s[r], F.lane, o); }
        __syncthreads();
        if (F.lane < 16) { float v = s[0];
#pragma unroll
            for (int r = 1; r < 16; ++r) v = F.lane == r ? s[r] : v;
            red[F.wave * 16 + F.lane] = v; }
        __syncthreads();
        float mean[16];
#pragma unroll
        for (int r = 0; r < 16; ++r) { float m = 0.f;
#pragma unroll
            for (int wv = 0; wv < 8; ++wv) m += red[wv * 16 + r];
            mean[r] = m * (1.f / 1024); }
#pragma unroll
        for (int r = 0; r < 16; ++r) { y0[r] -= mean[r]; y1[r] -= mean[r]; s[r] = y0[r] * y0[r] + y1[r] * y1[r]; }
#pragma unroll
        for (int o = 1; o < 64; o <<= 1) {
#pragma unroll
            for (int r = 0; r < 16; ++r) s[r] += shx(s[r], F.lane, o); }
        __syncthreads();
        if (F.lane < 16) { float v = s[0];
#pragma unroll
            for (int r = 1; r < 16; ++r) v = F.lane == r ? s[r] : v;
            red[F.wave * 16 + F.lane] = v; }
        __syncthreads();
        const v2f gg = *(const GAS v2f*)(gln + c), bl = *(const GAS v2f*)(bln + c);
#pragma unroll
        for (int r = 0; r < 16; ++r) { float q = 0.f;
#pragma unroll
            for (int wv = 0; wv < 8; ++wv) q += red[wv * 16 + r];
            const float rs = rsqrtf(q * (1.f / 1024) + EPS);
            const float z0 = y0[r] * rs * gg.x + bl.x, z1 = y1[r] * rs * gg.y + bl.y;
            *(GAS unsigned*)(vout + (size_t)(row0 + r) * 1024 + c) = pk2(z0 * fast_sig(z0), z1 * fast_sig(z1)); }
    }
    __syncthreads();
}
__device__ __forceinline__ void rp_ssd_conv(Frame& F, const bf16* xpre, const float* dtraw, const float* wc, const float* bc, const float* dtb, const float* alog, bf16* xbc, float* dt, float* acum) {
    for (int idx = F.bx * NTHR + F.tid; idx < (T / 32) * 384; idx += F.G * NTHR) {
        const int seg = idx / 384, cg = idx - seg * 384, c0 = 8 * cg, row0 = 32 * seg; int t0, L; row_pos(row0, t0, L);
        v2f w2[5][4], b2[4];
#pragma unroll
        for (int k = 0; k < 5; ++k) { const v4f a = *(const GAS v4f*)(wc + k * 3072 + c0), b = *(const GAS v4f*)(wc + k * 3072 + c0 + 4);
            w2[k][0] = (v2f){a.x, a.y}; w2[k][1] = (v2f){a.z, a.w}; w2[k][2] = (v2f){b.x, b.y}; w2[k][3] = (v2f){b.z, b.w}; }
        { const v4f a = *(const GAS v4f*)(bc + c0), b = *(const GAS v4f*)(bc + c0 + 4); b2[0] = (v2f){a.x, a.y}; b2[1] = (v2f){a.z, a.w}; b2[2] = (v2f){b.x, b.y}; b2[3] = (v2f){b.z, b.w}; }
        const bf16* base = xpre + (size_t)row0 * 3072 + c0;
#define SSC_OK(j) ((t0 + (j)) >= 0 && (t0 + (j)) < L)
#define SSC_LD(j) (*(const GAS v4u*)(base + (ptrdiff_t)(SSC_OK(j) ? (j) : 0) * 3072))
        v4u carry[4], cur[8], nxt[8];
#pragma unroll
        for (int k = 0; k < 4; ++k) carry[k] = SSC_LD(k - 2);
#pragma unroll
        for (int k = 0; k < 8; ++k) cur[k] = SSC_LD(k + 2);
        __builtin_amdgcn_sched_barrier(0);
#pragma unroll
        for (int k = 0; k < 4; ++k) if (!SSC_OK(k - 2)) carry[k] = (v4u){0u, 0u, 0u, 0u};
#pragma unroll
        for (int k = 0; k < 8; ++k) if (!SSC_OK(k + 2)) cur[k] = (v4u){0u, 0u, 0u, 0u};
#pragma unroll
        for (int c = 0; c < 4; ++c) {
            if (c < 3) {
#pragma unroll
                for (int k = 0; k < 8; ++k) nxt[k] = SSC_LD(8 * c + 10 + k); }
            __builtin_amdgcn_sched_barrier(0);
            v2f acc[8][4];
#pragma unroll
            for (int o = 0; o < 8; ++o)
#pragma unroll
                for (int p2 = 0; p2 < 4; ++p2) acc[o][p2] = b2[p2];
#pragma unroll
            for (int q = 0; q < 12; ++q) { const v4u rw = q < 4 ? carry[q] : cur[q - 4];
                const v2f x0 = (v2f){bflo(rw.x), bfhi(rw.x)}, x1 = (v2f){bflo(rw.y), bfhi(rw.y)}, x2 = (v2f){bflo(rw.z), bfhi(rw.z)}, x3 = (v2f){bflo(rw.w), bfhi(rw.w)};
#pragma unroll
                for (int o = 0; o < 8; ++o) { const int k = q - o; if (k >= 0 && k < 5) { acc[o][0] += x0 * w2[k][0]; acc[o][1] += x1 * w2[k][1]; acc[o][2] += x2 * w2[k][2]; acc[o][3] += x3 * w2[k][3]; } } }
#pragma unroll
            for (int o = 0; o < 8; ++o) { v4u ow;
                { const v2f v = acc[o][0]; ow.x = pk2(v.x * fast_sig(v.x), v.y * fast_sig(v.y)); } { const v2f v = acc[o][1]; ow.y = pk2(v.x * fast_sig(v.x), v.y * fast_sig(v.y)); }
                { const v2f v = acc[o][2]; ow.z = pk2(v.x * fast_sig(v.x), v.y * fast_sig(v.y)); } { const v2f v = acc[o][3]; ow.w = pk2(v.x * fast_sig(v.x), v.y * fast_sig(v.y)); }
                *(GAS v4u*)(xbc + (size_t)(row0 + 8 * c + o) * 3072 + c0) = ow; }
#pragma unroll
            for (int k = 0; k < 4; ++k) carry[k] = cur[4 + k];
            if (c < 3) {
#pragma unroll
                for (int k = 0; k < 8; ++k) cur[k] = SSC_OK(8 * c + 10 + k) ? nxt[k] : (v4u){0u, 0u, 0u, 0u}; }
        }
#undef SSC_OK
#undef SSC_LD
    }
    for (int it = F.gw; it < 64 * 64; it += F.NGW) {
        const int ch = it >> 6, e = it & 63, dir = e >> 5, row0 = 128 * ch, lane = F.lane;
        const float aa = -expf(alog[e]), bb = dtb[e];
        const int i0 = dir == 0 ? lane : 127 - lane, i1 = dir == 0 ? lane + 64 : 63 - lane;
        const float d0 = softplus_f(dtraw[(size_t)(row0 + i0) * 64 + e] + bb), d1 = softplus_f(dtraw[(size_t)(row0 + i1) * 64 + e] + bb);
        float s0 = d0 * aa, s1 = d1 * aa;
#pragma unroll
        for (int o = 1; o < 64; o <<= 1) { const float u0 = __builtin_bit_cast(float, __builtin_amdgcn_ds_bpermute((lane - o) << 2, __builtin_bit_cast(int, s0))), u1 = __builtin_bit_cast(float, __builtin_amdgcn_ds_bpermute((lane - o) << 2, __builtin_bit_cast(int, s1)));
            if (lane >= o) { s0 += u0; s1 += u1; } }
        s1 += __builtin_bit_cast(float, __builtin_amdgcn_readlane(__builtin_bit_cast(int, s0), 63));
        dt[(size_t)(row0 + i0) * 64 + e] = d0; dt[(size_t)(row0 + i1) * 64 + e] = d1;
        acum[(size_t)(row0 + i0) * 64 + e] = s0; acum[(size_t)(row0 + i1) * 64 + e] = s1;
    }
}
__device__ __forceinline__ void rp_ssd_gate(Frame& F, const bf16* y, const bf16* z, const float* gn, bf16* yn) {
    for (int row = F.gw; row < T; row += F.NGW) {
#pragma unroll
        for (int g = 0; g < 4; ++g) { const int c0 = g * 512 + 8 * F.lane; float zz[8], v[8]; ld8(z + (size_t)row * 2048 + c0, zz);
            float yb[8]; ld8(y + (size_t)row * 2048 + c0, v); ld8(y + (size_t)(T + row) * 2048 + c0, yb);
#pragma unroll
            for (int i = 0; i < 8; ++i) v[i] += yb[i];
            float ss = 0.f;
#pragma unroll
            for (int i = 0; i < 8; ++i) { v[i] = v[i] * zz[i] * fast_sig(zz[i]); ss += v[i] * v[i]; }
            const float r = rsqrtf(wsum(ss, F.lane) * (1.f / 512) + EPS);
#pragma unroll
            for (int i = 0; i < 8; ++i) v[i] = v[i] * r * gn[c0 + i];
            st8(yn + (size_t)row * 2048 + c0, v); }
    }
}

typedef short a_bf16x8 __attribute__((ext_vector_type(8)));
typedef short a_s16x4 __attribute__((ext_vector_type(4)));
typedef float a_f32x16 __attribute__((ext_vector_type(16)));
typedef float a_f32x2 __attribute__((ext_vector_type(2))); typedef __bf16 a_bf16x2 __attribute__((ext_vector_type(2)));
__device__ __forceinline__ unsigned a_cvtpk(float lo, float hi) { a_f32x2 v = {lo, hi}; a_bf16x2 b = __builtin_convertvector(v, a_bf16x2); return __builtin_bit_cast(unsigned, b); }
__device__ __forceinline__ a_s16x4 a_vtr(const LAS unsigned char* p) { return __builtin_bit_cast(a_s16x4, __builtin_amdgcn_ds_read_tr16_b64_v4i16((LAS a_s16x4*)p)); }
constexpr int AT_KS = 208, AT_VS = 192, AT_KB = 64 * AT_KS, AT_VB = 64 * AT_VS, AT_VOFF = 2 * AT_KB;
__device__ __forceinline__ void at_tile(Frame& F, LAS unsigned char* lds, int buf, int lane, const a_bf16x8 (&qf)[6], a_f32x16& o0, a_f32x16& o1, float& m, float& l) {
    const int r32 = lane & 31, hi = lane >> 5;
    a_f32x16 p0, p1;
#pragma unroll
    for (int r = 0; r < 16; ++r) { p0[r] = 0.f; p1[r] = 0.f; }
    { const LAS unsigned char* kp = lds + buf * AT_KB + r32 * AT_KS + hi * 16;
#pragma unroll
      for (int s = 0; s < 6; ++s) { const a_bf16x8 a0 = *(const LAS a_bf16x8*)(kp + 32 * s), a1 = *(const LAS a_bf16x8*)(kp + 32 * AT_KS + 32 * s);
          p0 = __builtin_amdgcn_mfma_f32_32x32x16_bf16(a0, qf[s], p0, 0, 0, 0); p1 = __builtin_amdgcn_mfma_f32_32x32x16_bf16(a1, qf[s], p1, 0, 0, 0); } }

    float mx = fmaxf(p0[0], p1[0]);
#pragma unroll
    for (int r = 1; r < 16; ++r) mx = fmaxf(mx, fmaxf(p0[r], p1[r]));
    mx = fmaxf(mx, shx(mx, lane, 32));
    const float mn = fmaxf(m, mx), alpha = __builtin_amdgcn_exp2f(m - mn); m = mn;
    float ps = 0.f;
#pragma unroll
    for (int r = 0; r < 16; ++r) { p0[r] = __builtin_amdgcn_exp2f(p0[r] - mn); p1[r] = __builtin_amdgcn_exp2f(p1[r] - mn); ps += p0[r] + p1[r]; }
    l = l * alpha + ps;
#pragma unroll
    for (int r = 0; r < 16; ++r) { o0[r] *= alpha; o1[r] *= alpha; }
    v4u pw[4];
    pw[0] = (v4u){a_cvtpk(p0[0], p0[1]), a_cvtpk(p0[2], p0[3]), a_cvtpk(p0[4], p0[5]), a_cvtpk(p0[6], p0[7])};
    pw[1] = (v4u){a_cvtpk(p0[8], p0[9]), a_cvtpk(p0[10], p0[11]), a_cvtpk(p0[12], p0[13]), a_cvtpk(p0[14], p0[15])};
    pw[2] = (v4u){a_cvtpk(p1[0], p1[1]), a_cvtpk(p1[2], p1[3]), a_cvtpk(p1[4], p1[5]), a_cvtpk(p1[6], p1[7])};
    pw[3] = (v4u){a_cvtpk(p1[8], p1[9]), a_cvtpk(p1[10], p1[11]), a_cvtpk(p1[12], p1[13]), a_cvtpk(p1[14], p1[15])};

    const LAS unsigned char* vp0 = lds + AT_VOFF + buf * AT_VB + (4 * hi + ((lane & 15) >> 2)) * AT_VS + (16 * ((lane >> 4) & 1) + 4 * (lane & 3)) * 2;
    a_s16x4 vl0[4], vh0[4], vl1[4], vh1[4];
#pragma unroll
    for (int bs = 0; bs < 4; ++bs) { const LAS unsigned char* vq = vp0 + (16 * bs) * AT_VS; vl0[bs] = a_vtr(vq); vh0[bs] = a_vtr(vq + 8 * AT_VS); vl1[bs] = a_vtr(vq + 64); vh1[bs] = a_vtr(vq + 8 * AT_VS + 64); }
#pragma unroll
    for (int bs = 0; bs < 4; ++bs) {
        const a_bf16x8 v0 = (a_bf16x8){vl0[bs][0], vl0[bs][1], vl0[bs][2], vl0[bs][3], vh0[bs][0], vh0[bs][1], vh0[bs][2], vh0[bs][3]}, v1 = (a_bf16x8){vl1[bs][0], vl1[bs][1], vl1[bs][2], vl1[bs][3], vh1[bs][0], vh1[bs][1], vh1[bs][2], vh1[bs][3]};
        const a_bf16x8 pb = __builtin_bit_cast(a_bf16x8, pw[bs]);
        o0 = __builtin_amdgcn_mfma_f32_32x32x16_bf16(v0, pb, o0, 0, 0, 0); o1 = __builtin_amdgcn_mfma_f32_32x32x16_bf16(v1, pb, o1, 0, 0, 0); }
}
__device__ __forceinline__ void ph_attn(Frame& F, const bf16* Q, const bf16* K, const bf16* KV, bf16* AO) {
    const int lane = F.lane, r32 = lane & 31, hi = lane >> 5, wave = F.wave, tid = F.tid;
    LAS unsigned char* lds = F.lds;
    const int kr_a = tid / 12, kp_a = tid % 12, kr_b = (tid + 512) / 12, kp_b = (tid + 512) % 12, vr = tid >> 3, vp = tid & 7;
    const bool has_b = tid < 256;
    for (int uu = F.vcu; uu < 512; uu += F.G) {
        int head, q0, NT, kbase_ctx, kbase_lat;
        if (uu < 256) { const int seq = uu >> 4; head = uu & 15; q0 = seq * 256; NT = 4; kbase_ctx = seq * 256; kbase_lat = 0; }
        else { const int u2 = uu - 256, b = u2 >> 6, qb = u2 & 3; head = (u2 >> 2) & 15; q0 = TP + b * 1024 + qb * 256; NT = 20; kbase_ctx = T + b * 256; kbase_lat = TP + b * 1024; }
        a_bf16x8 qf[6];
        { const bf16* qp = Q + ((size_t)(q0 + wave * 32 + r32) * 16 + head) * 96 + hi * 8;
#pragma unroll
          for (int s = 0; s < 6; ++s) qf[s] = *(const GAS a_bf16x8*)(qp + 16 * s); }
        a_f32x16 o0, o1;
#pragma unroll
        for (int r = 0; r < 16; ++r) { o0[r] = 0.f; o1[r] = 0.f; }
        float m = -INFINITY, l = 0.f;
        v4u ka0, kb0, vv0, ka1, kb1, vv1, ka2, kb2_, vv2;
#define AT_LOAD(t, KA, KB2, VV) do { const int kr0_ = (t) < 4 ? kbase_ctx + 64 * (t) : kbase_lat + 64 * ((t) - 4); \
            KA = *(const GAS v4u*)(K + ((size_t)(kr0_ + kr_a) * 16 + head) * 96 + kp_a * 8); \
            if (has_b) KB2 = *(const GAS v4u*)(K + ((size_t)(kr0_ + kr_b) * 16 + head) * 96 + kp_b * 8); \
            VV = *(const GAS v4u*)(KV + (size_t)(kr0_ + vr) * 2048 + head * 128 + 64 + vp * 8); } while (0)
#define AT_STORE(buf, KA, KB2, VV) do { *(LAS v4u*)(lds + (buf) * AT_KB + kr_a * AT_KS + kp_a * 16) = KA; \
            if (has_b) *(LAS v4u*)(lds + (buf) * AT_KB + kr_b * AT_KS + kp_b * 16) = KB2; \
            *(LAS v4u*)(lds + AT_VOFF + (buf) * AT_VB + vr * AT_VS + vp * 16) = VV; } while (0)
#define AT_STEP(k, SA, SB, SC, SD_, SE_, SF_, SG, SH, SI) if (t + (k) < NT) { \
            if (t + (k) + 3 < NT) AT_LOAD(t + (k) + 3, SA, SB, SC);            \
            at_tile(F, lds, (k) & 1, lane, qf, o0, o1, m, l); \
            if (t + (k) + 1 < NT) AT_STORE(((k) + 1) & 1, SD_, SE_, SF_);       \
            LDS_BARRIER(); }
        AT_LOAD(0, ka0, kb0, vv0); AT_LOAD(1, ka1, kb1, vv1); AT_LOAD(2, ka2, kb2_, vv2);
        AT_STORE(0, ka0, kb0, vv0);
        LDS_BARRIER();
#pragma unroll 1
        for (int t = 0; t < NT; t += 6) {
            AT_STEP(0, ka0, kb0, vv0, ka1, kb1, vv1, 0, 0, 0)
            AT_STEP(1, ka1, kb1, vv1, ka2, kb2_, vv2, 0, 0, 0)
            AT_STEP(2, ka2, kb2_, vv2, ka0, kb0, vv0, 0, 0, 0)
            AT_STEP(3, ka0, kb0, vv0, ka1, kb1, vv1, 0, 0, 0)
            AT_STEP(4, ka1, kb1, vv1, ka2, kb2_, vv2, 0, 0, 0)
            AT_STEP(5, ka2, kb2_, vv2, ka0, kb0, vv0, 0, 0, 0)
        }
#undef AT_STEP
#undef AT_LOAD
#undef AT_STORE
        l += shx(l, lane, 32);
        const float il = __builtin_amdgcn_rcpf(l);
        bf16* op = AO + (size_t)(q0 + wave * 32 + r32) * 1024 + head * 64 + 4 * hi;
#pragma unroll
        for (int g4 = 0; g4 < 4; ++g4) {
            v2u w0; w0.x = a_cvtpk(o0[4 * g4] * il, o0[4 * g4 + 1] * il); w0.y = a_cvtpk(o0[4 * g4 + 2] * il, o0[4 * g4 + 3] * il); *(GAS v2u*)(op + 8 * g4) = w0;
            v2u w1; w1.x = a_cvtpk(o1[4 * g4] * il, o1[4 * g4 + 1] * il); w1.y = a_cvtpk(o1[4 * g4 + 2] * il, o1[4 * g4 + 3] * il); *(GAS v2u*)(op + 32 + 8 * g4) = w1; }

    }
}
constexpr int SC_ST = 272, SC_XS = 144;
constexpr int SC_C = 0, SC_B = 128 * SC_ST, SC_M = 2 * 128 * SC_ST, SC_H = 3 * 128 * SC_ST, SC_X = SC_H + 64 * SC_ST, SC_XW = SC_X + 128 * SC_XS, SC_ARR = SC_XW + 128 * SC_XS;
static_assert(SC_ARR + 4 * 128 * 4 + 16 <= PTAB_OFF_C, "scan LDS map");
__device__ __forceinline__ int a_crow(int r, int hi) { return (r & 3) + 8 * (r >> 2) + 4 * hi; }
__device__ __forceinline__ void ph_scan(Frame& F, const bf16* xbc, const float* dt, const float* acg, const float* dsk, const float* st0, bf16* y, float* out) {
    const int lane = F.lane, r32 = lane & 31, hi = lane >> 5, wave = F.wave, tid = F.tid;
    LAS unsigned char* lds = F.lds;
    LAS float* acum = (LAS float*)(lds + SC_ARR); LAS float* wj = acum + 128; LAS float* ei = acum + 256; LAS float* dtj = acum + 384; LAS float* misc = acum + 512;
    const int q4 = (lane & 15) >> 2, gg = (lane >> 4) & 1, p4 = lane & 3;
    const int ib = wave >> 1, pb = wave & 1, nb = wave >> 1;
    v4u cr[4], br[4], xr[2];
    float pdt[2], pac[2], plast, pac_t, pdt_t;
#define SC_GLOADP(rowb_, g_, hd_, dir_) do { const int row0_ = (rowb_); \
        _Pragma("unroll") for (int k = 0; k < 4; ++k) { const int q = tid + 512 * k, rr = q >> 4, pp = q & 15; \
            cr[k] = *(const GAS v4u*)(xbc + (size_t)(row0_ + rr) * 3072 + 2560 + (g_) * 128 + pp * 8); br[k] = *(const GAS v4u*)(xbc + (size_t)(row0_ + rr) * 3072 + 2048 + (g_) * 128 + pp * 8); } \
        _Pragma("unroll") for (int k = 0; k < 2; ++k) { const int q = tid + 512 * k, rr = q >> 3, pp = q & 7; xr[k] = *(const GAS v4u*)(xbc + (size_t)(row0_ + rr) * 3072 + (hd_) * 64 + pp * 8); \
            pdt[k] = dt[(size_t)(row0_ + rr) * 64 + (dir_) * 32 + (hd_)]; pac[k] = acg[(size_t)(row0_ + rr) * 64 + (dir_) * 32 + (hd_)]; } \
        plast = acg[(size_t)(row0_ + ((dir_) == 0 ? 127 : 0)) * 64 + (dir_) * 32 + (hd_)]; \
        pac_t = acg[(size_t)(row0_ + (tid & 127)) * 64 + (dir_) * 32 + (hd_)]; pdt_t = dt[(size_t)(row0_ + (tid & 127)) * 64 + (dir_) * 32 + (hd_)]; } while (0)
#define SC_ITEM(slot_, ii_, seq_, hd_) do { if ((slot_) < 128) { seq_ = 16 + ((slot_) >> 5); hd_ = (slot_) & 31; } else { const int pi_ = 4 * ((slot_) - 128) + (ii_); seq_ = pi_ >> 5; hd_ = pi_ & 31; } } while (0)
    for (int slot = F.vcu; slot < 256; slot += F.G) {
        const int nitem = slot < 128 ? 1 : 4;
        { int seq0, hd0; SC_ITEM(slot, 0, seq0, hd0); SC_GLOADP(seq0 < 16 ? seq0 * 256 : TP + (seq0 - 16) * 1024, hd0 >> 3, hd0, 0); }
#pragma unroll 1
        for (int ii = 0; ii < nitem; ++ii) {
            int seq, hd;
            if (slot < 128) { seq = 16 + (slot >> 5); hd = slot & 31; } else { const int pi = 4 * (slot - 128) + ii; seq = pi >> 5; hd = pi & 31; }
            const int g = hd >> 3, r0 = seq < 16 ? seq * 256 : TP + (seq - 16) * 1024, nc = seq < 16 ? 2 : 8;
#pragma unroll 1
            for (int dir = 0; dir < 2; ++dir) {
                const float dd = dsk[dir * 32 + hd];
                a_f32x16 hacc;
                if (seq < 16) {
#pragma unroll
                    for (int r = 0; r < 16; ++r) hacc[r] = 0.f;
                } else { const float* s0 = st0 + ((((size_t)(seq - 16) * 2 + dir) * 32 + hd) * 64 + 32 * pb + r32) * 128 + 32 * nb + 4 * hi;
#pragma unroll
                    for (int g4 = 0; g4 < 4; ++g4) { const v4f t4 = *(const GAS v4f*)(s0 + 8 * g4); hacc[4 * g4] = t4.x; hacc[4 * g4 + 1] = t4.y; hacc[4 * g4 + 2] = t4.z; hacc[4 * g4 + 3] = t4.w; } }
#pragma unroll
                for (int g4 = 0; g4 < 4; ++g4) { v2u w; w.x = a_cvtpk(hacc[4 * g4], hacc[4 * g4 + 1]); w.y = a_cvtpk(hacc[4 * g4 + 2], hacc[4 * g4 + 3]);
                    *(LAS v2u*)(lds + SC_H + (32 * pb + r32) * SC_ST + (32 * nb + 8 * g4 + 4 * hi) * 2) = w; }
#pragma unroll 1
                for (int cc = 0; cc < nc; ++cc) {
                    const int c = dir == 0 ? cc : nc - 1 - cc, row0 = r0 + c * 128;
                    const int e = dir * 32 + hd;
                    const float last = plast;
                    LDS_BARRIER();
                    if (tid < 128) { const float ac = pac_t, dv = pdt_t;
                        acum[tid] = ac; dtj[tid] = dv; ei[tid] = __expf(ac); if (tid == 0) misc[0] = __expf(last); }
#pragma unroll
                    for (int k = 0; k < 4; ++k) { const int q = tid + 512 * k, rr = q >> 4, pp = q & 15; *(LAS v4u*)(lds + SC_C + rr * SC_ST + pp * 16) = cr[k]; *(LAS v4u*)(lds + SC_B + rr * SC_ST + pp * 16) = br[k]; }
#pragma unroll
                    for (int k = 0; k < 2; ++k) { const int q = tid + 512 * k, rr = q >> 3, pp = q & 7; *(LAS v4u*)(lds + SC_X + rr * SC_XS + pp * 16) = xr[k];
                        const float w = pdt[k] * __expf(last - pac[k]);
                        v4u s; s.x = a_cvtpk(bflo(xr[k].x) * w, bfhi(xr[k].x) * w); s.y = a_cvtpk(bflo(xr[k].y) * w, bfhi(xr[k].y) * w); s.z = a_cvtpk(bflo(xr[k].z) * w, bfhi(xr[k].z) * w); s.w = a_cvtpk(bflo(xr[k].w) * w, bfhi(xr[k].w) * w);
                        *(LAS v4u*)(lds + SC_XW + rr * SC_XS + pp * 16) = s; }
                    { int nrow = 0, nhd = hd, ndir = dir; bool hn = true;
                      if (cc + 1 < nc) nrow = r0 + (dir == 0 ? cc + 1 : nc - 2 - cc) * 128;
                      else if (dir == 0) { nrow = r0 + (nc - 1) * 128; ndir = 1; }
                      else if (ii + 1 < nitem) { int seqn; SC_ITEM(slot, ii + 1, seqn, nhd); nrow = seqn < 16 ? seqn * 256 : TP + (seqn - 16) * 1024; ndir = 0; }
                      else hn = false;
                      if (hn) SC_GLOADP(nrow, nhd >> 3, nhd, ndir); }
                    LDS_BARRIER();
#pragma unroll 1
                    for (int tt = 0; tt < 2; ++tt) {
                        int lt = tt == 0 ? wave : (wave < 2 ? 8 + wave : 10 + (wave - 2));
                        const int ta = lt == 0 ? 0 : lt == 1 ? 0 : lt == 2 ? 0 : lt == 3 ? 0 : lt == 4 ? 1 : lt == 5 ? 1 : lt == 6 ? 1 : lt == 7 ? 2 : lt == 8 ? 2 : lt == 9 ? 3 : lt == 10 ? 1 : lt == 11 ? 2 : lt == 12 ? 2 : lt == 13 ? 3 : lt == 14 ? 3 : 3;
                        const int tb = lt == 0 ? 0 : lt == 1 ? 1 : lt == 2 ? 2 : lt == 3 ? 3 : lt == 4 ? 1 : lt == 5 ? 2 : lt == 6 ? 3 : lt == 7 ? 2 : lt == 8 ? 3 : lt == 9 ? 3 : lt == 10 ? 0 : lt == 11 ? 0 : lt == 12 ? 1 : lt == 13 ? 0 : lt == 14 ? 1 : 2;
                        const int jb = dir == 0 ? ta : tb, ibg = dir == 0 ? tb : ta;
                        const bool dead = lt >= 10;
                        a_f32x16 gt;
#pragma unroll
                        for (int r = 0; r < 16; ++r) gt[r] = 0.f;
                        if (!dead) {
                            const LAS unsigned char* ap = lds + SC_B + (32 * jb + r32) * SC_ST + hi * 16; const LAS unsigned char* bp = lds + SC_C + (32 * ibg + r32) * SC_ST + hi * 16;
#pragma unroll
                            for (int s = 0; s < 8; ++s) gt = __builtin_amdgcn_mfma_f32_32x32x16_bf16(*(const LAS a_bf16x8*)(ap + 32 * s), *(const LAS a_bf16x8*)(bp + 32 * s), gt, 0, 0, 0);
                            const int i = 32 * ibg + r32; const float ai = acum[i];
                            v4f aj[4], dj[4];
#pragma unroll
                            for (int g4 = 0; g4 < 4; ++g4) { aj[g4] = *(const LAS v4f*)(acum + 32 * jb + 8 * g4 + 4 * hi); dj[g4] = *(const LAS v4f*)(dtj + 32 * jb + 8 * g4 + 4 * hi); }
#pragma unroll
                            for (int r = 0; r < 16; ++r) { const int j = 32 * jb + a_crow(r, hi); const bool keep = dir == 0 ? j <= i : j >= i;
                                const float e = __builtin_amdgcn_exp2f(fminf(ai - aj[r >> 2][r & 3], 0.f) * 1.4426950408889634f) * dj[r >> 2][r & 3];
                                gt[r] = keep ? gt[r] * e + (j == i ? dd : 0.f) : 0.f; }
                        }
#pragma unroll
                        for (int g4 = 0; g4 < 4; ++g4) { v2u w; w.x = a_cvtpk(gt[4 * g4], gt[4 * g4 + 1]); w.y = a_cvtpk(gt[4 * g4 + 2], gt[4 * g4 + 3]);
                            *(LAS v2u*)(lds + SC_M + (32 * ibg + r32) * SC_ST + (32 * jb + 8 * g4 + 4 * hi) * 2) = w; }
                    }
                    a_f32x16 yo;
#pragma unroll
                    for (int r = 0; r < 16; ++r) yo[r] = 0.f;
                    { const LAS unsigned char* ap = lds + SC_C + (32 * ib + r32) * SC_ST + hi * 16; const LAS unsigned char* bp = lds + SC_H + (32 * pb + r32) * SC_ST + hi * 16;
#pragma unroll
                      for (int s = 0; s < 8; ++s) yo = __builtin_amdgcn_mfma_f32_32x32x16_bf16(*(const LAS a_bf16x8*)(ap + 32 * s), *(const LAS a_bf16x8*)(bp + 32 * s), yo, 0, 0, 0); }
                    LDS_BARRIER();
                    a_f32x16 yd;
#pragma unroll
                    for (int r = 0; r < 16; ++r) yd[r] = 0.f;
                    { const LAS unsigned char* ap = lds + SC_M + (32 * ib + r32) * SC_ST + hi * 16; const LAS unsigned char* xp = lds + SC_X + (8 * hi + q4) * SC_XS + (32 * pb + 16 * gg + 4 * p4) * 2;
#pragma unroll
                      for (int s = 0; s < 8; ++s) { const a_s16x4 l0 = a_vtr(xp + (16 * s) * SC_XS), h0 = a_vtr(xp + (16 * s + 4) * SC_XS);
                          const a_bf16x8 xb = (a_bf16x8){l0[0], l0[1], l0[2], l0[3], h0[0], h0[1], h0[2], h0[3]};
                          yd = __builtin_amdgcn_mfma_f32_32x32x16_bf16(*(const LAS a_bf16x8*)(ap + 32 * s), xb, yd, 0, 0, 0); } }
                    { bf16* yp = y + (size_t)dir * T * 2048 + (size_t)(row0 + 32 * ib) * 2048 + hd * 64 + 32 * pb + r32;
                      v4f e4[4];
#pragma unroll
                      for (int g4 = 0; g4 < 4; ++g4) e4[g4] = *(const LAS v4f*)(ei + 32 * ib + 8 * g4 + 4 * hi);
#pragma unroll
                      for (int r = 0; r < 16; ++r) { const int i = a_crow(r, hi); const float v = yd[r] + e4[r >> 2][r & 3] * yo[r]; yp[(size_t)i * 2048] = (bf16)f2bf(v); } }
                    { const float dec = misc[0];
#pragma unroll
                      for (int r = 0; r < 16; ++r) hacc[r] *= dec;
                      const LAS unsigned char* bq = lds + SC_B + (8 * hi + q4) * SC_ST + (32 * nb + 16 * gg + 4 * p4) * 2; const LAS unsigned char* xq = lds + SC_XW + (8 * hi + q4) * SC_XS + (32 * pb + 16 * gg + 4 * p4) * 2;
#pragma unroll
                      for (int s = 0; s < 8; ++s) { const a_s16x4 bl = a_vtr(bq + (16 * s) * SC_ST), bh = a_vtr(bq + (16 * s + 4) * SC_ST), xl = a_vtr(xq + (16 * s) * SC_XS), xh = a_vtr(xq + (16 * s + 4) * SC_XS);
                          const a_bf16x8 av = (a_bf16x8){bl[0], bl[1], bl[2], bl[3], bh[0], bh[1], bh[2], bh[3]}, bv = (a_bf16x8){xl[0], xl[1], xl[2], xl[3], xh[0], xh[1], xh[2], xh[3]};
                          hacc = __builtin_amdgcn_mfma_f32_32x32x16_bf16(av, bv, hacc, 0, 0, 0); } }
#pragma unroll
                    for (int g4 = 0; g4 < 4; ++g4) { v2u w; w.x = a_cvtpk(hacc[4 * g4], hacc[4 * g4 + 1]); w.y = a_cvtpk(hacc[4 * g4 + 2], hacc[4 * g4 + 3]);
                        *(LAS v2u*)(lds + SC_H + (32 * pb + r32) * SC_ST + (32 * nb + 8 * g4 + 4 * hi) * 2) = w; }
                }
                if (seq < 16) { float* o = out + OUT_SSM + ((((size_t)seq * 2 + dir) * 32 + hd) * 64 + 32 * pb + r32) * 128 + 32 * nb + 4 * hi;
#pragma unroll
                    for (int g4 = 0; g4 < 4; ++g4) { v4f t4; t4.x = hacc[4 * g4]; t4.y = hacc[4 * g4 + 1]; t4.z = hacc[4 * g4 + 2]; t4.w = hacc[4 * g4 + 3]; *(GAS v4f*)(o + 8 * g4) = t4; } }
            }
        }
    }
#undef SC_GLOADP
#undef SC_ITEM
    LDS_BARRIER();
}

constexpr int NPHASE = 30;
enum Op { OP_P0, OP_NORM1, OP_G_LAT, OP_FIN1, OP_G_QKV, OP_FIN2, OP_ATTN, OP_G_WO, OP_NORM2, OP_G_FF1, OP_G_FF2, OP_G_PW1, OP_DWCONV, OP_G_PW2, OP_G_SSI, OP_SSCONV, OP_SCAN, OP_GATE, OP_G_SSO };
__device__ __forceinline__ void phase_decode(int ph, int& layer, int& op) {
    if (ph == 0) { layer = 0; op = OP_P0; return; }
    if (ph <= 9) { layer = 0; const int r = ph - 1; op = r == 0 ? OP_NORM1 : r == 1 ? OP_G_LAT : r == 2 ? OP_FIN1 : r == 3 ? OP_G_QKV : r == 4 ? OP_FIN2 : r == 5 ? OP_ATTN : r == 6 ? OP_G_WO : r == 7 ? OP_G_FF1 : OP_G_FF2; }
    else if (ph <= 14) { layer = 1; const int r = ph - 10; op = r == 0 ? OP_G_PW1 : r == 1 ? OP_DWCONV : r == 2 ? OP_G_PW2 : r == 3 ? OP_G_FF1 : OP_G_FF2; }
    else if (ph <= 21) { layer = 2; const int r = ph - 15; op = r == 0 ? OP_G_SSI : r == 1 ? OP_SSCONV : r == 2 ? OP_SCAN : r == 3 ? OP_GATE : r == 4 ? OP_G_SSO : r == 5 ? OP_G_FF1 : OP_G_FF2; }
    else { layer = 3; const int r = ph - 22; op = r == 0 ? OP_G_LAT : r == 1 ? OP_FIN1 : r == 2 ? OP_G_QKV : r == 3 ? OP_FIN2 : r == 4 ? OP_ATTN : r == 5 ? OP_G_WO : r == 6 ? OP_G_FF1 : OP_G_FF2; }
}
struct MArgs { const float* in[38]; float* out; unsigned char* ws; int ph_lo, ph_hi; };
constexpr int PTAB_OFF = PTAB_OFF_C;
__global__ void __launch_bounds__(NTHR, 2) mega_fwd(MArgs args) {
    extern __shared__ __attribute__((aligned(16))) unsigned char lds_raw[];
    LAS unsigned char* lds = (LAS unsigned char*)lds_raw;
    volatile LAS unsigned* PT0 = (volatile LAS unsigned*)(lds + PTAB_OFF);
    volatile LAS unsigned* MISC = (volatile LAS unsigned*)(lds + MISC_OFF);
    { const int t0 = threadIdx.x;
      if (t0 < 40) { const unsigned long long p = t0 < 38 ? (unsigned long long)args.in[t0] : t0 == 38 ? (unsigned long long)args.out : (unsigned long long)args.ws;
          PT0[2 * t0] = (unsigned)p; PT0[2 * t0 + 1] = (unsigned)(p >> 32); }
      if (t0 < 64) MISC[t0] = 0u; }
    __syncthreads();
    XcdBarrier bar = xcd_barrier_post((unsigned*)((unsigned char*)ldp(PT0, PT_WS) + WS_CTL) + CW_BAR, MISC + 8);
    const int wave0 = __builtin_amdgcn_readfirstlane(threadIdx.x >> 6);
    const int ph_hi = args.ph_hi;
    for (int ph = args.ph_lo; ph < ph_hi; ++ph) {
        Frame F;
        { int w = wave0; asm volatile("" : "+s"(w)); F.wave = w; }
        F.lds = lds; F.lane = olane(); F.tid = F.wave * 64 + F.lane;
        const int bx = obid();
        F.G = gridDim.x; F.vcu = (F.G % 8 == 0) ? (bx % 8) * (F.G / 8) + bx / 8 : bx;
        F.gw = F.vcu * NWAVES + F.wave; F.NGW = F.G * NWAVES; F.PT = PT0; F.bx = bx;
        int layer, op; phase_decode(ph, layer, op);
        const int j = layer / 3;
        switch (op) {
        case OP_P0: p0_prologue(F); break;
        case OP_NORM1: { unsigned char* ws = WSP; float* x = OUTP; const float* xlo = layer == 0 ? INP(I_XP) : x; const float* xhi = layer == 0 ? INP(I_XS) - (size_t)TP * 1024 : x;
            rp_normmod(F, xlo, xhi, INP(I_GN1) + layer * 1024, (const float*)(ws + WS_MODS) + (size_t)layer * 5 * 6144, 0, 1024, (bf16*)(ws + WS_H)); rp_tables(F); } break;
        case OP_NORM2: { unsigned char* ws = WSP; float* x = OUTP;
            rp_normmod(F, x, x, INP(I_GN2) + layer * 1024, (const float*)(ws + WS_MODS) + (size_t)layer * 5 * 6144, 3072, 4096, (bf16*)(ws + WS_H)); } break;
        case OP_G_LAT: { unsigned char* ws = WSP; pg8::Gemm g{(const bf16*)(ws + WS_H), (const bf16*)(ws + W_MLA + j * MLA_WB + MW_CAT), T, 768, 1024}; pg8::StaticOrder S; S.init(T, 2 * 768, F.G, F.bx);
            const int s_ = 2 * layer; pg8::EpiF32<1> E{(float*)(ws + A_LAT), 768, layer == 0 ? nullptr : (const float*)(ws + WS_STAT) + s_ * 8192, layer == 0 ? nullptr : (const float*)(ws + WS_SW) + (size_t)s_ * 5 * 5632}; pg8::gemm_phase<pg8::EpiF32<1>, pg8::StaticOrder, true, true, true>(F.lds, g, S, E, F.wave); } break;
        case OP_FIN1: { unsigned char* ws = WSP; rp_mla_fin1(F, (const float*)(ws + A_LAT), INP(I_GQ) + j * 384, INP(I_GKV) + j * 256, (bf16*)(ws + A_QN), (bf16*)(ws + WS_CKV + j * CKV_B), OUTP, j); } break;
        case OP_G_QKV: {
#pragma unroll 1
            for (int w = 0; w < 2; ++w) {
                unsigned char* ws = WSP; unsigned char* wm = ws + W_MLA + j * MLA_WB;
                pg8::Gemm g = w == 0 ? pg8::Gemm{(const bf16*)(ws + A_QN), (const bf16*)(wm + MW_UQ), T, 1536, 384} : pg8::Gemm{(const bf16*)(ws + WS_CKV + j * CKV_B), (const bf16*)(wm + MW_UKV), T + NCTX, 2048, 256};
                pg8::StaticOrder S; S.init(g.M, g.N, F.G, w == 0 ? F.bx : (int)((F.bx + 64) % F.G));
                pg8::EpiBf16P E{w == 0 ? (bf16*)(ws + A_QRAW) : (bf16*)(ws + A_KVRAW), g.N};
                pg8::gemm_phase<pg8::EpiBf16P, pg8::StaticOrder, true, true>(F.lds, g, S, E, F.wave);
            } } break;
        case OP_FIN2: { unsigned char* ws = WSP; rp_mla_fin2(F, (const bf16*)(ws + A_QRAW), (const bf16*)(ws + A_KVRAW), (const float*)(ws + A_LAT), INP(I_CKPE) + (size_t)j * 8192, INP(I_GQN) + j * 96, INP(I_GKN) + j * 96,
                                                        (const float*)(ws + WS_ROPE), (bf16*)(ws + A_QB), (bf16*)(ws + A_KB)); } break;
        case OP_ATTN: { unsigned char* ws = WSP; ph_attn(F, (const bf16*)(ws + A_QB), (const bf16*)(ws + A_KB), (const bf16*)(ws + A_KVRAW), (bf16*)(ws + A_AO)); } break;
        case OP_G_WO: case OP_G_PW2: case OP_G_SSO: case OP_G_FF2: {
            unsigned char* ws = WSP; float* x = OUTP;
            const float* rlo = (layer == 0 && op != OP_G_FF2) ? INP(I_XP) : x; const float* rhi = (layer == 0 && op != OP_G_FF2) ? INP(I_XS) - (size_t)TP * 1024 : x;
            pg8::Gemm g; const float* bias = nullptr; int goff = 2048;
            if (op == OP_G_WO) g = pg8::Gemm{(const bf16*)(ws + A_AO), (const bf16*)(ws + W_MLA + j * MLA_WB + MW_O), T, 1024, 1024};
            else if (op == OP_G_PW2) { g = pg8::Gemm{(const bf16*)(ws + A_V), (const bf16*)(ws + W_CV2), T, 1024, 1024}; bias = INP(I_CVB2); }
            else if (op == OP_G_SSO) g = pg8::Gemm{(const bf16*)(ws + A_YN), (const bf16*)(ws + W_SSO), T, 1024, 2048};
            else { g = pg8::Gemm{(const bf16*)(ws + A_ACT), (const bf16*)(ws + W_FF + layer * FF_WB + FW_OUT), T, 1024, 2816}; goff = 5120; }
            pg8::StaticOrder S; S.init(T, 2 * 1024, F.G, F.bx);
            float* xdst = x;
            const int sn_ = 2 * layer + (op == OP_G_FF2 ? 2 : 1);
            pg8::EpiResid<1> E{rlo, rhi, xdst, (const float*)(ws + WS_MODS) + (size_t)layer * 5 * 6144, goff, bias,
                               sn_ < 8 ? (bf16*)(ws + WS_H) : nullptr, (const float*)(ws + WS_GT) + (size_t)(sn_ & 7) * 5 * 1024, (float*)(ws + WS_STAT) + (sn_ & 7) * 8192};
            pg8::gemm_phase<pg8::EpiResid<1>, pg8::StaticOrder, true, true, true>(F.lds, g, S, E, F.wave); } break;
        case OP_G_FF1: { unsigned char* ws = WSP; pg8::Gemm g{(const bf16*)(ws + WS_H), (const bf16*)(ws + W_FF + layer * FF_WB + FW_IN), T, 5632, 1024}; pg8::StaticOrder S; S.init(T, 5632, F.G, F.bx);
            const int s_ = 2 * layer + 1; pg8::EpiGlu<0> E{(bf16*)(ws + A_ACT), 2816, nullptr, 2816, (const float*)(ws + WS_STAT) + s_ * 8192, (const float*)(ws + WS_SW) + (size_t)s_ * 5 * 5632}; pg8::gemm_phase<pg8::EpiGlu<0>, pg8::StaticOrder, true, true>(F.lds, g, S, E, F.wave); } break;
        case OP_G_PW1: { unsigned char* ws = WSP; pg8::Gemm g{(const bf16*)(ws + WS_H), (const bf16*)(ws + W_CV1), T, 2048, 1024}; pg8::StaticOrder S; S.init(T, 2048, F.G, F.bx);
            const int s_ = 2 * layer; pg8::EpiGlu<1> E{(bf16*)(ws + A_U), 1024, INP(I_CVB1), 1024, (const float*)(ws + WS_STAT) + s_ * 8192, (const float*)(ws + WS_SW) + (size_t)s_ * 5 * 5632}; pg8::gemm_phase<pg8::EpiGlu<1>, pg8::StaticOrder, true, true>(F.lds, g, S, E, F.wave); } break;
        case OP_DWCONV: { unsigned char* ws = WSP; rp_dwconv(F, (const bf16*)(ws + A_U), INP(I_CVWD), INP(I_CVBD), INP(I_CVGL), INP(I_CVBL), (bf16*)(ws + A_V)); } break;
        case OP_G_SSI: { unsigned char* ws = WSP; pg8::Gemm g{(const bf16*)(ws + WS_H), (const bf16*)(ws + W_SSI), T, 5376, 1024}; pg8::StaticOrder S; S.init(T, 5376, F.G, F.bx);
            const int s_ = 2 * layer; pg8::EpiSsdIn E{(bf16*)(ws + A_Z), (bf16*)(ws + A_XPRE), (float*)(ws + A_DTRAW), (const float*)(ws + WS_STAT) + s_ * 8192, (const float*)(ws + WS_SW) + (size_t)s_ * 5 * 5632}; pg8::gemm_phase<pg8::EpiSsdIn, pg8::StaticOrder, true, true>(F.lds, g, S, E, F.wave); } break;
        case OP_SSCONV: { unsigned char* ws = WSP; rp_ssd_conv(F, (const bf16*)(ws + A_XPRE), (const float*)(ws + A_DTRAW), INP(I_SSWC), INP(I_SSBC), INP(I_SSDTB), INP(I_SSAL), (bf16*)(ws + A_XBC), (float*)(ws + A_DT), (float*)(ws + A_ACUM)); } break;
        case OP_SCAN: { unsigned char* ws = WSP; ph_scan(F, (const bf16*)(ws + A_XBC), (const float*)(ws + A_DT), (const float*)(ws + A_ACUM), INP(I_SSD), INP(I_SSM), (bf16*)(ws + A_Y), OUTP); } break;
        case OP_GATE: { unsigned char* ws = WSP; rp_ssd_gate(F, (const bf16*)(ws + A_Y), (const bf16*)(ws + A_Z), INP(I_SSGN), (bf16*)(ws + A_YN)); } break;
        default: break;
        }

        if (ph + 1 < ph_hi) xcd_barrier(bar);

    }
}

extern "C" void kernel_launch(void* const* d_in, const int* in_sizes, int n_in, void* d_out, int out_size, void* d_ws, size_t ws_size, hipStream_t stream) {
    static int grid = 0;
    if (grid == 0) {
        int dev = 0, cus = 0;
        if (hipGetDevice(&dev) != hipSuccess || hipDeviceGetAttribute(&cus, hipDeviceAttributeMultiprocessorCount, dev) != hipSuccess) { fprintf(stderr, "kernel_launch: device query failed\n"); grid = -1; return; }
        if (hipFuncSetAttribute((const void*)mega_fwd, hipFuncAttributeMaxDynamicSharedMemorySize, LDS_BYTES) != hipSuccess) { fprintf(stderr, "kernel_launch: hipFuncSetAttribute failed\n"); grid = -1; return; }
        (void)hipGetLastError();
        grid = cus;
    }
    if (grid < 0) return;
    (void)hipMemsetAsync((char*)d_ws + WS_CTL, 0, CTL_ZERO_BYTES, stream);
    MArgs a{};
    for (int i = 0; i < 38; ++i) a.in[i] = (const float*)d_in[i];
    a.out = (float*)d_out; a.ws = (unsigned char*)d_ws;
    a.ph_lo = 0; a.ph_hi = NPHASE;
    hipLaunchKernelGGL(mega_fwd, dim3(grid), dim3(NTHR), LDS_BYTES, stream, a);
}
```

Before: 1.614 ms.

## Fuse MLA latent norm into GEMM epilogues and defer weight conversion into barriers

Removes the separate FIN1 phase. The latent GEMM epilogue now applies the RMSNorm gain, writes the bf16 q/ckv tensors and accumulates per-row sums of squares with atomics. The following up-projection GEMMs apply the rsqrt scaling in their own epilogues. Most of the prologue weight conversion (transpose to bf16 plus the adaLN shift-weight products) moves into idle waves during the grid barriers between phases. Smaller changes widen the prologue load batch and software-pipeline the SSD gate loop; the cost is extra atomics, a more complex barrier path and the risk of ordering hazards for weights converted late.

```diff
diff --git a/kernel.hip b/kernel.hip
--- a/kernel.hip
+++ b/kernel.hip
@@ -108,18 +108,75 @@
         if (rstat) body<true>(acc, u, wr_, wc_); else body<false>(acc, u, wr_, wc_);
     }
 };
+struct EpiLat {
+    static constexpr bool PERM = false, AFTER_DRAIN = false, STAGE_IN = false;
+    float* C; const float* rstat; const float* sw; bf16_t* QN; bf16_t* CKV; const float* gq; const float* gkv; float* stq; float* stkv;
+    template <bool HN> __device__ __forceinline__ void body(const f32x4 (&acc)[2][2][4][2], const Unit& u, int wr, int wc) const {
+        const int t_ = olane(), fr = t_ & 15, fq = t_ >> 4;
+        const int row0 = u.pm * BM + wr * 64 + fr, col0 = u.pn * HALF + wc * 32 + 4 * fq;
+        float rs[2][4]; f32x4 s4[2], g4[2];
+#pragma unroll
+        for (int ai = 0; ai < 2; ++ai)
+#pragma unroll
+            for (int m = 0; m < 4; ++m) rs[ai][m] = HN ? ld4f(rstat + row0 + ai * HALF + m * 16) : 1.f;
+        const bool isq = u.pn < 3, isn = u.pn < 5;
+#pragma unroll
+        for (int n = 0; n < 2; ++n) { s4[n] = HN ? ld16f(sw + (size_t)cond_of_pm(u.pm) * SW_LD + col0 + n * 16) : (f32x4){0.f, 0.f, 0.f, 0.f};
+            g4[n] = (f32x4){0.f, 0.f, 0.f, 0.f}; if (isn) g4[n] = ld16f(isq ? gq + col0 + n * 16 : gkv + (col0 - 384) + n * 16); }
+        if (HN) {
+#pragma unroll
+            for (int ai = 0; ai < 2; ++ai)
+#pragma unroll
+                for (int m = 0; m < 4; ++m) rs[ai][m] = __builtin_amdgcn_rsqf(rs[ai][m] * (1.f / 1024) + 1e-6f);
+        }
+        bf16_t* nb = isq ? QN + col0 : CKV + (col0 - 384); const int nld = isq ? 384 : 256;
+        const bool wf = u.pn >= 5 || (u.pn >= 3 && u.pm < 16);
+        float ss[2][4];
+#pragma unroll
+        for (int ai = 0; ai < 2; ++ai)
+#pragma unroll
+            for (int m = 0; m < 4; ++m) { const int row = row0 + ai * HALF + m * 16; float* rowp = C + (size_t)row * 768 + col0; float q = 0.f;
+#pragma unroll
+                for (int n = 0; n < 2; ++n) { f32x4 v = acc[ai][0][m][n]; if (HN) v = v * rs[ai][m] + s4[n]; if (wf) st16f(rowp + n * 16, v);
+                    if (isn) { const f32x4 y = v * g4[n]; u32x2 w; w.x = cvt_pk_bf16(y[0], y[1]); w.y = cvt_pk_bf16(y[2], y[3]); st8(nb + (size_t)row * nld + n * 16, w);
+                        q += (v[0] * v[0] + v[1] * v[1]) + (v[2] * v[2] + v[3] * v[3]); } }
+                ss[ai][m] = q; }
+        if (isn) { float* st = isq ? stq : stkv;
+#pragma unroll
+            for (int ai = 0; ai < 2; ++ai)
+#pragma unroll
+                for (int m = 0; m < 4; ++m) { float q = ss[ai][m];
+                    q += __builtin_bit_cast(float, __builtin_amdgcn_ds_bpermute((t_ ^ 16) << 2, __builtin_bit_cast(int, q)));
+                    q += __builtin_bit_cast(float, __builtin_amdgcn_ds_bpermute((t_ ^ 32) << 2, __builtin_bit_cast(int, q)));
+                    if (fq == 0) atomicAdd(st + row0 + ai * HALF + m * 16, q); } }
+    }
+    __device__ __forceinline__ void operator()(const f32x4 (&acc)[2][2][4][2], const Unit& u, int wr_, int wc_, int fr_, int fq_, const PG8_LAS unsigned char* tab) const {
+        (void)fr_; (void)fq_; (void)tab;
+        if (rstat) body<true>(acc, u, wr_, wc_); else body<false>(acc, u, wr_, wc_);
+    }
+};
 struct EpiBf16P {
-    static constexpr bool PERM = true, AFTER_DRAIN = false, STAGE_IN = false;
-    bf16_t* O; int ldc;
+    static constexpr bool PERM = true, AFTER_DRAIN = false, STAGE_IN = true;
+    bf16_t* O; int ldc; const float* rstat; float inv_n;
+    __device__ __forceinline__ void stage_in(const Unit& u, int slot, int wid, int lane, PG8_LAS unsigned char* tabs) const { stage_rstat_sw(rstat, rstat, u, slot, wid, lane, tabs); }
     __device__ __forceinline__ void operator()(const f32x4 (&acc)[2][2][4][2], const Unit& u, int wr_, int wc_, int fr_, int fq_, const PG8_LAS unsigned char* tab) const {
-        const int t_ = olane(), wr = wr_, wc = wc_, fr = t_ & 15, fq = t_ >> 4; (void)fr_; (void)fq_; (void)tab;
+        const int t_ = olane(), wr = wr_, wc = wc_, fr = t_ & 15, fq = t_ >> 4; (void)fr_; (void)fq_;
         const int row0 = u.pm * BM + wr * 64 + fr, col0 = u.pn * BM + wc * 32 + 8 * fq;
+        float rs[2][4];
 #pragma unroll
         for (int ai = 0; ai < 2; ++ai)
 #pragma unroll
+            for (int m = 0; m < 4; ++m) rs[ai][m] = ((const PG8_LAS float*)tab)[ai * HALF + wr * 64 + m * 16 + fr];
+#pragma unroll
+        for (int ai = 0; ai < 2; ++ai)
+#pragma unroll
+            for (int m = 0; m < 4; ++m) rs[ai][m] = __builtin_amdgcn_rsqf(rs[ai][m] * inv_n + 1e-6f);
+#pragma unroll
+        for (int ai = 0; ai < 2; ++ai)
+#pragma unroll
             for (int m = 0; m < 4; ++m) { bf16_t* rowp = O + (size_t)(row0 + ai * HALF + m * 16) * ldc + col0;
 #pragma unroll
-                for (int bj = 0; bj < 2; ++bj) { const f32x4 v0 = acc[ai][bj][m][0], v1 = acc[ai][bj][m][1]; u32x4 w;
+                for (int bj = 0; bj < 2; ++bj) { const f32x4 v0 = acc[ai][bj][m][0] * rs[ai][m], v1 = acc[ai][bj][m][1] * rs[ai][m]; u32x4 w;
                     w.x = cvt_pk_bf16(v0[0], v0[1]); w.y = cvt_pk_bf16(v0[2], v0[3]); w.z = cvt_pk_bf16(v1[0], v1[1]); w.w = cvt_pk_bf16(v1[2], v1[3]);
                     st16(rowp + bj * HALF, w); } }
     }
@@ -410,6 +467,7 @@
 constexpr size_t A_Z = WS_AR, A_XPRE = A_Z + 32 * MiB, A_DTRAW = A_XPRE + 48 * MiB, A_XBC = A_DTRAW + 2 * MiB, A_DT = A_XBC + 48 * MiB, A_Y = A_DT + 2 * MiB, A_YN = A_XPRE, A_ACUM = A_Y + 64 * MiB;
 constexpr size_t A_ACT = WS_AR + 200 * MiB;
 static_assert(A_AO + 16 * MiB <= A_ACT && A_ACUM + 2 * MiB <= A_ACT && A_ACT + 44 * MiB <= 384 * MiB, "arena map");
+constexpr size_t WS_STQ = 64 * 1024, WS_STKV = 128 * 1024;
 constexpr int CW_BAR = 4096;
 constexpr int LDS_BYTES = 163840, RING_BYTES = 131072, MISC_OFF = 163840 - 256, PTAB_OFF_C = MISC_OFF - 512;
 
@@ -477,10 +535,8 @@
     nloc = mine > 0u ? mine : 1u; nx = cnt > 0u ? cnt : 1u;
 }
 
-__device__ __forceinline__ void xcd_barrier(const XcdBarrier& b) {
-    asm volatile("s_waitcnt vmcnt(0)" ::: "memory");
-    __syncthreads();
-    if (threadIdx.x == 0) {
+__device__ __forceinline__ void xcd_barrier_protocol(const XcdBarrier& b) {
+    {
         unsigned* bar = b.bar;
         __builtin_amdgcn_s_waitcnt(0);
         unsigned nloc = b.st[0], nx = b.st[1];
@@ -503,9 +559,13 @@
             asm volatile("s_waitcnt vmcnt(0)" ::: "memory");
         }
     }
+}
+__device__ __forceinline__ void xcd_barrier(const XcdBarrier& b) {
+    asm volatile("s_waitcnt vmcnt(0)" ::: "memory");
     __syncthreads();
-}
-
+    if (threadIdx.x == 0) xcd_barrier_protocol(b);
+    __syncthreads();
+}
 struct Frame {
     LAS unsigned char* lds; int tid, lane, wave, vcu, G, gw, NGW, bx;
     volatile LAS unsigned* PT;
@@ -528,12 +588,16 @@
 }
 constexpr float QSCALE = 0.10206207261596577f * 1.4426950408889634f;
 
-struct P0Item { const float* W; bf16* WT; int K, N, mode, H, roff, k0, n0; };
+struct P0Item { const float* W; bf16* WT; int K, N, mode, H, roff, k0, n0; const float* sh; float* sw; };
 __device__ __forceinline__ void p0_item_load(const P0Item& J, int lane, v4f (&t)[8]) {
 #pragma unroll
     for (int i = 0; i < 8; ++i) t[i] = *(const GAS v4f*)(J.W + (size_t)(J.k0 + 8 * i + (lane >> 3)) * J.N + J.n0 + 4 * (lane & 7));
 }
-__device__ __forceinline__ void p0_item_finish(const P0Item& J, int lane, const v4f (&t)[8], LAS float* scr) {
+__device__ __forceinline__ void p0_item_shift(const P0Item& J, int lane, v4f (&sv)[5][2]) {
+#pragma unroll
+    for (int cc = 0; cc < 5; ++cc) { const float* sp = J.sh + (size_t)cc * 6144 + J.k0 + 8 * (lane & 7); sv[cc][0] = *(const GAS v4f*)sp; sv[cc][1] = *(const GAS v4f*)(sp + 4); }
+}
+__device__ __forceinline__ void p0_item_finish(const P0Item& J, int lane, const v4f (&t)[8], LAS float* scr, const v4f (&sv)[5][2]) {
 #pragma unroll
     for (int i = 0; i < 8; ++i) { LAS float* d = scr + (8 * i + (lane >> 3)) * 33 + 4 * (lane & 7); d[0] = t[i].x; d[1] = t[i].y; d[2] = t[i].z; d[3] = t[i].w; }
     LDS_WAIT(); asm volatile("" ::: "memory");
@@ -545,6 +609,27 @@
         else { const int f = col < J.H ? col : col - J.H; drow = 256 * (f >> 7) + 128 * ((f >> 2) & 1) + 32 * ((f >> 5) & 3) + (col < J.H ? 0 : 16) + 4 * ((f >> 3) & 3) + (f & 3); }
         v4u o; o.x = pk2(s[0 * 33], s[1 * 33]); o.y = pk2(s[2 * 33], s[3 * 33]); o.z = pk2(s[4 * 33], s[5 * 33]); o.w = pk2(s[6 * 33], s[7 * 33]);
         *(GAS v4u*)(J.WT + (size_t)drow * J.K + J.k0 + 8 * c) = o; }
+    if (J.sw) {
+        float pw[4][5];
+#pragma unroll
+        for (int cc = 0; cc < 5; ++cc) { const v4f s0 = sv[cc][0], s1 = sv[cc][1];
+#pragma unroll
+            for (int j = 0; j < 4; ++j) { const LAS float* q = scr + (8 * c) * 33 + (lane >> 3) + 8 * j;
+                pw[j][cc] = (s0.x * q[0 * 33] + s0.y * q[1 * 33] + s0.z * q[2 * 33] + s0.w * q[3 * 33]) + (s1.x * q[4 * 33] + s1.y * q[5 * 33] + s1.z * q[6 * 33] + s1.w * q[7 * 33]); } }
+#pragma unroll
+        for (int o = 1; o < 8; o <<= 1) {
+#pragma unroll
+            for (int j = 0; j < 4; ++j)
+#pragma unroll
+                for (int cc = 0; cc < 5; ++cc) pw[j][cc] += shx(pw[j][cc], lane, o); }
+        if (c == 0) {
+#pragma unroll
+            for (int j = 0; j < 4; ++j) { const int col = J.n0 + (lane >> 3) + 8 * j; int drow;
+                if (J.mode == 0) drow = J.roff + col;
+                else { const int f = col < J.H ? col : col - J.H; drow = 256 * (f >> 7) + 128 * ((f >> 2) & 1) + 32 * ((f >> 5) & 3) + (col < J.H ? 0 : 16) + 4 * ((f >> 3) & 3) + (f & 3); }
+#pragma unroll
+                for (int cc = 0; cc < 5; ++cc) atomicAdd(J.sw + (size_t)cc * pg8::SW_LD + drow, pw[j][cc]); } }
+    }
     LDS_WAIT(); asm volatile("" ::: "memory");
 }
 __device__ __forceinline__ void p0_job(int q, int& inp, size_t& soff, int& K, int& N, size_t& doff, int& mode, int& H, int& roff) {
@@ -563,9 +648,78 @@
         if (t == 0) { inp = I_FFWI; soff = (size_t)l * 1024 * 5632; K = 1024; N = 5632; doff = W_FF + (size_t)l * FF_WB + FW_IN; mode = 1; H = 2816; }
         else { inp = I_FFWO; soff = (size_t)l * 2816 * 1024; K = 2816; N = 1024; doff = W_FF + (size_t)l * FF_WB + FW_OUT; } }
 }
+__device__ __forceinline__ int p0_sw_of_job(int q) { return q == 10 ? 2 : q == 12 ? 4 : (q == 5 || q == 6) ? 6 : (q >= 16 && !((q - 14) & 1)) ? 2 * ((q - 14) >> 1) + 1 : -1; }
 constexpr int P0_NITEMS = 2 * ((1024 / 64) * (384 / 32) + (1024 / 64) * (288 / 32) + (384 / 64) * (1536 / 32) + (256 / 64) * (2048 / 32) + (1024 / 64) * (1024 / 32))
                         + (1024 / 64) * (2048 / 32) + (1024 / 64) * (1024 / 32) + (1024 / 64) * (5184 / 32) + (2048 / 64) * (1024 / 32)
                         + 4 * ((1024 / 64) * (5632 / 32) + (2816 / 64) * (1024 / 32));
+__device__ __forceinline__ void p0_convert(Frame& F, unsigned qmask, int ww, int nww, bool fuse) {
+    unsigned char* ws = WSP;
+    LAS float* scr = (LAS float*)(F.lds + F.wave * 8448);
+    int total = 0;
+#pragma unroll 1
+    for (int q = 0; q < 22; ++q) if ((qmask >> q) & 1u) { int inp, K, N, mode, H, roff; size_t soff, doff; p0_job(q, inp, soff, K, N, doff, mode, H, roff); total += (K / 64) * (N / 32); }
+    for (int it = ww; it < total; it += 2 * nww) {
+        P0Item J[2]; bool have1 = it + nww < total;
+#pragma unroll
+        for (int e = 0; e < 2; ++e) {
+            int r = e == 0 ? it : (have1 ? it + nww : it), inp = 0, K = 64, N = 32, mode = 0, H = 0, roff = 0, qq = 0; size_t soff = 0, doff = 0;
+#pragma unroll 1
+            for (int q = 0; q < 22; ++q) { if (!((qmask >> q) & 1u)) continue; p0_job(q, inp, soff, K, N, doff, mode, H, roff); qq = q; const int ni = (K / 64) * (N / 32); if (r < ni) break; r -= ni; }
+            const int nblk = N / 32;
+            J[e].W = INP(inp) + soff; J[e].WT = (bf16*)(ws + doff); J[e].K = K; J[e].N = N; J[e].mode = mode; J[e].H = H; J[e].roff = roff; J[e].k0 = 64 * (r / nblk); J[e].n0 = 32 * (r % nblk);
+            const int sidx = fuse ? p0_sw_of_job(qq) : -1;
+            J[e].sh = nullptr; J[e].sw = nullptr;
+            if (sidx >= 0) { J[e].sh = (const float*)(ws + WS_MODS) + (size_t)(sidx >> 1) * 5 * 6144 + ((sidx & 1) ? 3072 : 0); J[e].sw = (float*)(ws + WS_SW) + (size_t)sidx * 5 * pg8::SW_LD; }
+        }
+        v4f t0[8], t1[8];
+        p0_item_load(J[0], F.lane, t0); p0_item_load(J[1], F.lane, t1);
+        v4f sv0[5][2], sv1[5][2];
+#pragma unroll
+        for (int cc = 0; cc < 5; ++cc) { sv0[cc][0] = sv0[cc][1] = sv1[cc][0] = sv1[cc][1] = (v4f){0.f, 0.f, 0.f, 0.f}; }
+        if (J[0].sw) p0_item_shift(J[0], F.lane, sv0);
+        if (J[1].sw) p0_item_shift(J[1], F.lane, sv1);
+        p0_item_finish(J[0], F.lane, t0, scr, sv0);
+        if (have1) p0_item_finish(J[1], F.lane, t1, scr, sv1);
+    }
+}
+constexpr unsigned P0_Q_NOW = 0x1fu | (1u << 14);
+constexpr int P0_WIN_LAST = 12;
+__device__ __forceinline__ int p0_def_job(int i) { return i == 0 ? 15 : i == 1 ? 10 : i == 2 ? 11 : i == 3 ? 16 : i == 4 ? 17 : i == 5 ? 12 : i == 6 ? 13 : i == 7 ? 18 : i == 8 ? 19 : i < 14 ? i - 4 : i == 14 ? 20 : 21; }
+constexpr int P0_WIN_CAP = 1792;
+static_assert(P0_WIN_CAP * P0_WIN_LAST >= 20624, "deferred items fit the windows");
+__device__ __forceinline__ bool p0_def_item(Frame& F, int r, P0Item& J) {
+    unsigned char* ws = WSP;
+    int inp = 0, K = 64, N = 32, mode = 0, H = 0, roff = 0, qq = 0; size_t soff = 0, doff = 0; bool found = false;
+#pragma unroll 1
+    for (int i = 0; i < 16; ++i) { qq = p0_def_job(i); p0_job(qq, inp, soff, K, N, doff, mode, H, roff); const int ni = (K / 64) * (N / 32); if (r < ni) { found = true; break; } r -= ni; }
+    if (!found) return false;
+    const int nblk = N / 32;
+    J.W = INP(inp) + soff; J.WT = (bf16*)(ws + doff); J.K = K; J.N = N; J.mode = mode; J.H = H; J.roff = roff; J.k0 = 64 * (r / nblk); J.n0 = 32 * (r % nblk);
+    const int sidx = p0_sw_of_job(qq); J.sh = nullptr; J.sw = nullptr;
+    if (sidx >= 0) { J.sh = (const float*)(ws + WS_MODS) + (size_t)(sidx >> 1) * 5 * 6144 + ((sidx & 1) ? 3072 : 0); J.sw = (float*)(ws + WS_SW) + (size_t)sidx * 5 * pg8::SW_LD; }
+    return true;
+}
+constexpr int P0_DUMP = 161792;
+static_assert(P0_DUMP + 1024 <= PTAB_OFF_C, "prefetch dump area");
+__device__ __forceinline__ void p0_window(Frame& F, int w) {
+    for (int e = F.bx * (NWAVES - 1) + (F.wave - 1); e < P0_WIN_CAP; e += F.G * (NWAVES - 1)) {
+        P0Item J;
+        if (!p0_def_item(F, (w - 1) * P0_WIN_CAP + e, J)) return;
+        v4f t0[8], sv[5][2];
+        p0_item_load(J, F.lane, t0);
+#pragma unroll
+        for (int cc = 0; cc < 5; ++cc) { sv[cc][0] = sv[cc][1] = (v4f){0.f, 0.f, 0.f, 0.f}; }
+        if (J.sw) p0_item_shift(J, F.lane, sv);
+        p0_item_finish(J, F.lane, t0, (LAS float*)(F.lds + F.wave * 8448), sv);
+    }
+}
+__device__ __forceinline__ void xcd_barrier_work(const XcdBarrier& b, Frame& F, int w) {
+    asm volatile("s_waitcnt vmcnt(0)" ::: "memory");
+    __syncthreads();
+    if (threadIdx.x == 0) xcd_barrier_protocol(b);
+    if (F.wave != 0 && w >= 1 && w <= P0_WIN_LAST) p0_window(F, w);
+    __syncthreads();
+}
 __device__ __forceinline__ void p0_prologue(Frame& F) {
     unsigned char* ws = WSP;
     LAS float* s = (LAS float*)F.lds;
@@ -579,12 +733,13 @@
 #pragma unroll
         for (int cc = 0; cc < 5; ++cc) acc[cc] = (v4f){0.f, 0.f, 0.f, 0.f};
 #pragma unroll 1
-        for (int kb = 0; kb < 64; kb += 16) {
-            v4f wv[16];
-#pragma unroll
-            for (int k = 0; k < 16; ++k) wv[k] = *(const GAS v4f*)(W + (size_t)(kb + k) * 6144);
-#pragma unroll
-            for (int k = 0; k < 16; ++k)
+        for (int kb = 0; kb < 64; kb += 32) {
+            v4f wv[32];
+#pragma unroll
+            for (int k = 0; k < 32; ++k) wv[k] = *(const GAS v4f*)(W + (size_t)(kb + k) * 6144);
+            __builtin_amdgcn_sched_barrier(0);
+#pragma unroll
+            for (int k = 0; k < 32; ++k)
 #pragma unroll
                 for (int cc = 0; cc < 5; ++cc) acc[cc] += wv[k] * s[cc * 1024 + ks * 64 + kb + k];
         }
@@ -600,22 +755,8 @@
             for (int cc = 0; cc < 5; ++cc) atomicAdd(&mods[((size_t)l * 5 + cc) * 6144 + cb * 2048 + col], tbl[cc * 2048 + col] + bb); }
     }
     __syncthreads();
-    LAS float* scr = (LAS float*)(F.lds + F.wave * 8448);
-    for (int it = F.gw; it < P0_NITEMS; it += 2 * F.NGW) {
-        P0Item J[2]; bool have1 = it + F.NGW < P0_NITEMS;
-#pragma unroll
-        for (int e = 0; e < 2; ++e) {
-            int r = e == 0 ? it : (have1 ? it + F.NGW : it), inp = 0, K = 64, N = 32, mode = 0, H = 0, roff = 0; size_t soff = 0, doff = 0;
-#pragma unroll 1
-            for (int q = 0; q < 22; ++q) { p0_job(q, inp, soff, K, N, doff, mode, H, roff); const int ni = (K / 64) * (N / 32); if (r < ni) break; r -= ni; }
-            const int nblk = N / 32;
-            J[e].W = INP(inp) + soff; J[e].WT = (bf16*)(ws + doff); J[e].K = K; J[e].N = N; J[e].mode = mode; J[e].H = H; J[e].roff = roff; J[e].k0 = 64 * (r / nblk); J[e].n0 = 32 * (r % nblk);
-        }
-        v4f t0[8], t1[8];
-        p0_item_load(J[0], F.lane, t0); p0_item_load(J[1], F.lane, t1);
-        p0_item_finish(J[0], F.lane, t0, scr);
-        if (have1) p0_item_finish(J[1], F.lane, t1, scr);
-    }
+    p0_convert(F, P0_Q_NOW, F.gw, F.NGW, false);
+    { float* SWz = (float*)(ws + WS_SW) + 2 * 5 * 5632; for (int idx = F.bx * NTHR + F.tid; idx < 6 * 5 * 5632; idx += F.G * NTHR) SWz[idx] = 0.f; }
     for (int it = F.gw; it < 384; it += F.NGW) {
         bf16* rowp = it < 192 ? (bf16*)(ws + W_MLA + (it / 96) * MLA_WB + MW_CAT) + (size_t)(672 + it % 96) * 1024 : (bf16*)(ws + W_SSI) + (size_t)(5184 + it - 192) * 1024;
         const v4u z = {0u, 0u, 0u, 0u}; ((GAS v4u*)rowp)[F.lane] = z; ((GAS v4u*)rowp)[64 + F.lane] = z;
@@ -626,6 +767,7 @@
         v2u o; o.x = pk2(v.x, v.y); o.y = pk2(v.z, v.w);
         ((GAS v2u*)((bf16*)(ws + WS_CKV + j * CKV_B) + (size_t)(T + rr) * 256))[F.lane] = o;
     }
+    for (int i = F.bx * NTHR + F.tid; i < 2 * NCTX; i += F.G * NTHR) ((float*)(ws + WS_STKV))[(i >> 10) * (T + NCTX) + T + (i & 1023)] = 256.f * (1.f - 1e-6f);
     if (F.bx == 0) for (int i = F.tid; i < 640; i += NTHR) { const int pos = i >> 3, fi = i & 7; const float p = (float)(pos < 16 ? pos : pos - 16);
         const float a = p * rope_inv(fi); float* tab = (float*)(ws + WS_ROPE); tab[2 * i] = cosf(a); tab[2 * i + 1] = sinf(a); }
 }
@@ -656,26 +798,6 @@
                 *(GAS v2u*)(h + (size_t)rows[k] * 1024 + c) = w; } }
     }
 }
-__device__ __forceinline__ void rp_mla_fin1(Frame& F, const float* lat, const float* gq, const float* gkv, bf16* qn, bf16* ckv, float* out, int j) {
-    for (int row = F.gw; row < T; row += F.NGW) {
-        const float* lr = lat + (size_t)row * 768;
-        v2f q[3]; float ss = 0.f;
-#pragma unroll
-        for (int i = 0; i < 3; ++i) { q[i] = *(const GAS v2f*)(lr + 2 * F.lane + 128 * i); ss += q[i].x * q[i].x + q[i].y * q[i].y; }
-        float r = rsqrtf(wsum(ss, F.lane) * (1.f / 384) + EPS);
-#pragma unroll
-        for (int i = 0; i < 3; ++i) { const int c = 2 * F.lane + 128 * i; *(GAS unsigned*)(qn + (size_t)row * 384 + c) = pk2(q[i].x * r * gq[c], q[i].y * r * gq[c + 1]); }
-        v2f k[2]; ss = 0.f;
-#pragma unroll
-        for (int i = 0; i < 2; ++i) { k[i] = *(const GAS v2f*)(lr + 384 + 2 * F.lane + 128 * i); ss += k[i].x * k[i].x + k[i].y * k[i].y; }
-        r = rsqrtf(wsum(ss, F.lane) * (1.f / 256) + EPS);
-#pragma unroll
-        for (int i = 0; i < 2; ++i) { const int c = 2 * F.lane + 128 * i; const float c0 = k[i].x * r * gkv[c], c1 = k[i].y * r * gkv[c + 1];
-            *(GAS unsigned*)(ckv + (size_t)row * 256 + c) = pk2(c0, c1);
-            if (row < TP) { v2f o; o.x = c0; o.y = c1; *(GAS v2f*)(out + OUT_CKV + (((size_t)(row >> 8) * 2 + j) * 256 + (row & 255)) * 256 + c) = o; } }
-        if (row < TP && F.lane < 32) out[OUT_KPE + (((size_t)(row >> 8) * 2 + j) * 256 + (row & 255)) * 32 + F.lane] = lr[640 + F.lane];
-    }
-}
 __device__ __forceinline__ void rope32_tab(float* pe, int t, const float* tab) {
     const v2f* tr = (const v2f*)tab + (t >> 6) * 8; const v2f* tc = (const v2f*)tab + (16 + (t & 63)) * 8;
 #pragma unroll
@@ -684,7 +806,21 @@
         cs = tc[i]; x1 = pe[16 + i]; x2 = pe[24 + i]; pe[16 + i] = x1 * cs.x - x2 * cs.y; pe[24 + i] = x2 * cs.x + x1 * cs.y;
     }
 }
+struct RopeCS { v4f r[4], c[4]; };
+__device__ __forceinline__ void rope_load(RopeCS& R, int t, const float* tab) {
+    const float* tr = tab + (t >> 6) * 16; const float* tc = tab + (16 + (t & 63)) * 16;
+#pragma unroll
+    for (int i = 0; i < 4; ++i) { R.r[i] = *(const GAS v4f*)(tr + 4 * i); R.c[i] = *(const GAS v4f*)(tc + 4 * i); }
+}
+__device__ __forceinline__ void rope_apply(float* pe, const RopeCS& R) {
+#pragma unroll
+    for (int i = 0; i < 8; ++i) {
+        float cx = (i & 1) ? R.r[i >> 1].z : R.r[i >> 1].x, sy = (i & 1) ? R.r[i >> 1].w : R.r[i >> 1].y; float x1 = pe[i], x2 = pe[i + 8]; pe[i] = x1 * cx - x2 * sy; pe[i + 8] = x2 * cx + x1 * sy;
+        cx = (i & 1) ? R.c[i >> 1].z : R.c[i >> 1].x; sy = (i & 1) ? R.c[i >> 1].w : R.c[i >> 1].y; x1 = pe[16 + i]; x2 = pe[24 + i]; pe[16 + i] = x1 * cx - x2 * sy; pe[24 + i] = x2 * cx + x1 * sy;
+    }
+}
 __device__ __forceinline__ void ld8(const bf16* p, float* d) { const v4u w = *(const GAS v4u*)p; d[0] = bflo(w.x); d[1] = bfhi(w.x); d[2] = bflo(w.y); d[3] = bfhi(w.y); d[4] = bflo(w.z); d[5] = bfhi(w.z); d[6] = bflo(w.w); d[7] = bfhi(w.w); }
+__device__ __forceinline__ void up8(const v4u w, float* d) { d[0] = bflo(w.x); d[1] = bfhi(w.x); d[2] = bflo(w.y); d[3] = bfhi(w.y); d[4] = bflo(w.z); d[5] = bfhi(w.z); d[6] = bflo(w.w); d[7] = bfhi(w.w); }
 __device__ __forceinline__ void st8(bf16* p, const float* d) { v4u w; w.x = pk2(d[0], d[1]); w.y = pk2(d[2], d[3]); w.z = pk2(d[4], d[5]); w.w = pk2(d[6], d[7]); *(GAS v4u*)p = w; }
 __device__ __forceinline__ void rp_tables(Frame& F) {
     unsigned char* ws = WSP; const float* mods = (const float*)(ws + WS_MODS); float* GTb = (float*)(ws + WS_GT); float* SWb = (float*)(ws + WS_SW);
@@ -693,14 +829,9 @@
         const float g = (s & 1) ? INP(I_GN2)[layer * 1024 + k] : INP(I_GN1)[layer * 1024 + k];
         GTb[idx] = g * (1.f + mods[((size_t)layer * 5 + c) * 6144 + ((s & 1) ? 4096 : 1024) + k]);
     }
-    constexpr int NR1 = 5632, NR2 = 2048, NR4 = 5376, NR6 = 768;
-    constexpr int TOT = 4 * NR1 + NR2 + NR4 + NR6;
-    for (int it = F.gw; it < TOT / 4; it += F.NGW) {
-        int s, n; const bf16* Wt; const int i4 = 4 * it;
-        if (i4 < 4 * NR1) { const int l = i4 / NR1; n = i4 % NR1; s = 2 * l + 1; Wt = (const bf16*)(ws + W_FF + (size_t)l * FF_WB + FW_IN); }
-        else if (i4 < 4 * NR1 + NR2) { n = i4 - 4 * NR1; s = 2; Wt = (const bf16*)(ws + W_CV1); }
-        else if (i4 < 4 * NR1 + NR2 + NR4) { n = i4 - 4 * NR1 - NR2; s = 4; Wt = (const bf16*)(ws + W_SSI); }
-        else { n = i4 - 4 * NR1 - NR2 - NR4; s = 6; Wt = (const bf16*)(ws + W_MLA + MLA_WB + MW_CAT); }
+    constexpr int NR1 = 5632;
+    for (int it = F.gw; it < NR1 / 4; it += F.NGW) {
+        const int s = 1, n = 4 * it; const bf16* Wt = (const bf16*)(ws + W_FF + FW_IN);
         const int layer = s >> 1, shoff = (s & 1) ? 3072 : 0;
         v4u wr[4][2];
 #pragma unroll
@@ -731,26 +862,39 @@
             SWb[((size_t)s * 5 + c) * 5632 + n + r] = v; }
     }
 }
-__device__ __forceinline__ void rp_mla_fin2(Frame& F, const bf16* qraw, const bf16* kvraw, const float* lat, const float* ckpe_j, const float* gqn, const float* gkn, const float* tab, bf16* Q, bf16* K) {
+__device__ __forceinline__ void rp_mla_fin2(Frame& F, const bf16* qraw, const bf16* kvraw, const float* lat, const float* ckpe_j, const float* gqn, const float* gkn, const float* tab, bf16* Q, bf16* K,
+                                            const float* stkv, const float* gkv, float* out, int j) {
+    for (int row = F.gw; row < TP; row += F.NGW) {
+        const float* lr = lat + (size_t)row * 768; const float r = __builtin_amdgcn_rsqf(stkv[row] * (1.f / 256) + EPS);
+        const v4f v = *(const GAS v4f*)(lr + 384 + 4 * F.lane), g = *(const GAS v4f*)(gkv + 4 * F.lane);
+        *(GAS v4f*)(out + OUT_CKV + (((size_t)(row >> 8) * 2 + j) * 256 + (row & 255)) * 256 + 4 * F.lane) = v * r * g;
+        if (F.lane < 32) *(GAS float*)(out + OUT_KPE + (((size_t)(row >> 8) * 2 + j) * 256 + (row & 255)) * 32 + F.lane) = *(const GAS float*)(lr + 640 + F.lane);
+    }
     for (int idx = F.bx * NTHR + F.tid; idx < T * 32; idx += F.G * NTHR) {
         const int row = idx >> 5, hd = (idx >> 1) & 15, hf = idx & 1; const bool latent = row >= TP; const int tl = (row - TP) & 1023;
-        float v[48]; float ss = 0.f;
+        float v[48]; float ss = 0.f; RopeCS R; v4f gq[12];
 #pragma unroll
         for (int i = 0; i < 6; ++i) ld8(qraw + (size_t)row * 1536 + hd * 96 + hf * 48 + 8 * i, v + 8 * i);
+#pragma unroll
+        for (int i = 0; i < 12; ++i) gq[i] = *(const GAS v4f*)(gqn + hf * 48 + 4 * i);
+        if (latent && hf) rope_load(R, tl, tab);
 #pragma unroll
         for (int d = 0; d < 48; ++d) ss += v[d] * v[d];
         ss += shx(ss, F.lane, 1);
         const float r = rsqrtf(ss * (1.f / 96) + EPS) * QSCALE;
 #pragma unroll
-        for (int d = 0; d < 48; ++d) v[d] = v[d] * r * gqn[hf * 48 + d];
-        if (latent && hf) rope32_tab(v + 16, tl, tab);
+        for (int d = 0; d < 48; ++d) v[d] = v[d] * r * gq[d >> 2][d & 3];
+        if (latent && hf) rope_apply(v + 16, R);
 #pragma unroll
         for (int i = 0; i < 6; ++i) st8(Q + ((size_t)row * 16 + hd) * 96 + hf * 48 + 8 * i, v + 8 * i);
     }
     asm volatile("" ::: "memory");
     for (int idx = F.bx * NTHR + F.tid; idx < (T + NCTX) * 32; idx += F.G * NTHR) {
         const int row = idx >> 5, hd = (idx >> 1) & 15, hf = idx & 1; const bool latent = row >= TP && row < T; const int tl = (row - TP) & 1023;
-        float v[48]; float ss = 0.f;
+        float v[48]; float ss = 0.f; RopeCS R; v4f gk[12];
+#pragma unroll
+        for (int i = 0; i < 12; ++i) gk[i] = *(const GAS v4f*)(gkn + hf * 48 + 4 * i);
+        if (latent && hf) rope_load(R, tl, tab);
         if (hf == 0) {
 #pragma unroll
             for (int i = 0; i < 6; ++i) ld8(kvraw + (size_t)row * 2048 + hd * 128 + 8 * i, v + 8 * i);
@@ -766,8 +910,8 @@
         ss += shx(ss, F.lane, 1);
         const float r = rsqrtf(ss * (1.f / 96) + EPS);
 #pragma unroll
-        for (int d = 0; d < 48; ++d) v[d] = v[d] * r * gkn[hf * 48 + d];
-        if (latent && hf) rope32_tab(v + 16, tl, tab);
+        for (int d = 0; d < 48; ++d) v[d] = v[d] * r * gk[d >> 2][d & 3];
+        if (latent && hf) rope_apply(v + 16, R);
 #pragma unroll
         for (int i = 0; i < 6; ++i) st8(K + ((size_t)row * 16 + hd) * 96 + hf * 48 + 8 * i, v + 8 * i);
     }
@@ -908,19 +1052,32 @@
     }
 }
 __device__ __forceinline__ void rp_ssd_gate(Frame& F, const bf16* y, const bf16* z, const float* gn, bf16* yn) {
-    for (int row = F.gw; row < T; row += F.NGW) {
-#pragma unroll
-        for (int g = 0; g < 4; ++g) { const int c0 = g * 512 + 8 * F.lane; float zz[8], v[8]; ld8(z + (size_t)row * 2048 + c0, zz);
-            float yb[8]; ld8(y + (size_t)row * 2048 + c0, v); ld8(y + (size_t)(T + row) * 2048 + c0, yb);
-#pragma unroll
-            for (int i = 0; i < 8; ++i) v[i] += yb[i];
+    v4f gv[4][2];
+#pragma unroll
+    for (int g = 0; g < 4; ++g) { gv[g][0] = *(const GAS v4f*)(gn + g * 512 + 8 * F.lane); gv[g][1] = *(const GAS v4f*)(gn + g * 512 + 8 * F.lane + 4); }
+    v4u cz[4], ca[4], cb[4], nz[4], na[4], nb[4];
+    int row = F.gw;
+    if (row < T) {
+#pragma unroll
+        for (int g = 0; g < 4; ++g) { const size_t o = (size_t)row * 2048 + g * 512 + 8 * F.lane; cz[g] = *(const GAS v4u*)(z + o); ca[g] = *(const GAS v4u*)(y + o); cb[g] = *(const GAS v4u*)(y + (size_t)T * 2048 + o); } }
+    for (; row < T; row += F.NGW) {
+        const int nrow = row + F.NGW;
+        if (nrow < T) {
+#pragma unroll
+            for (int g = 0; g < 4; ++g) { const size_t o = (size_t)nrow * 2048 + g * 512 + 8 * F.lane; nz[g] = *(const GAS v4u*)(z + o); na[g] = *(const GAS v4u*)(y + o); nb[g] = *(const GAS v4u*)(y + (size_t)T * 2048 + o); } }
+        __builtin_amdgcn_sched_barrier(0);
+#pragma unroll
+        for (int g = 0; g < 4; ++g) { const int c0 = g * 512 + 8 * F.lane; float zz[8], v[8], yb[8];
+            up8(cz[g], zz); up8(ca[g], v); up8(cb[g], yb);
             float ss = 0.f;
 #pragma unroll
-            for (int i = 0; i < 8; ++i) { v[i] = v[i] * zz[i] * fast_sig(zz[i]); ss += v[i] * v[i]; }
-            const float r = rsqrtf(wsum(ss, F.lane) * (1.f / 512) + EPS);
-#pragma unroll
-            for (int i = 0; i < 8; ++i) v[i] = v[i] * r * gn[c0 + i];
+            for (int i = 0; i < 8; ++i) { v[i] = (v[i] + yb[i]) * zz[i] * fast_sig(zz[i]); ss += v[i] * v[i]; }
+            const float r = __builtin_amdgcn_rsqf(wsum(ss, F.lane) * (1.f / 512) + EPS);
+#pragma unroll
+            for (int i = 0; i < 8; ++i) v[i] = v[i] * r * gv[g][i >> 2][i & 3];
             st8(yn + (size_t)row * 2048 + c0, v); }
+#pragma unroll
+        for (int g = 0; g < 4; ++g) { cz[g] = nz[g]; ca[g] = na[g]; cb[g] = nb[g]; }
     }
 }
 
@@ -1025,7 +1182,7 @@
 }
 constexpr int SC_ST = 272, SC_XS = 144;
 constexpr int SC_C = 0, SC_B = 128 * SC_ST, SC_M = 2 * 128 * SC_ST, SC_H = 3 * 128 * SC_ST, SC_X = SC_H + 64 * SC_ST, SC_XW = SC_X + 128 * SC_XS, SC_ARR = SC_XW + 128 * SC_XS;
-static_assert(SC_ARR + 4 * 128 * 4 + 16 <= PTAB_OFF_C, "scan LDS map");
+static_assert(SC_ARR + 4 * 128 * 4 + 16 <= PTAB_OFF_C && SC_ARR + 4 * 128 * 4 + 16 <= P0_DUMP, "scan LDS map (the weight prefetch's dump area lies above it)");
 __device__ __forceinline__ int a_crow(int r, int hi) { return (r & 3) + 8 * (r >> 2) + 4 * hi; }
 __device__ __forceinline__ void ph_scan(Frame& F, const bf16* xbc, const float* dt, const float* acg, const float* dsk, const float* st0, bf16* y, float* out) {
     const int lane = F.lane, r32 = lane & 31, hi = lane >> 5, wave = F.wave, tid = F.tid;
@@ -1157,14 +1314,14 @@
     LDS_BARRIER();
 }
 
-constexpr int NPHASE = 30;
-enum Op { OP_P0, OP_NORM1, OP_G_LAT, OP_FIN1, OP_G_QKV, OP_FIN2, OP_ATTN, OP_G_WO, OP_NORM2, OP_G_FF1, OP_G_FF2, OP_G_PW1, OP_DWCONV, OP_G_PW2, OP_G_SSI, OP_SSCONV, OP_SCAN, OP_GATE, OP_G_SSO };
+constexpr int NPHASE = 28;
+enum Op { OP_P0, OP_NORM1, OP_G_LAT, OP_G_QKV, OP_FIN2, OP_ATTN, OP_G_WO, OP_NORM2, OP_G_FF1, OP_G_FF2, OP_G_PW1, OP_DWCONV, OP_G_PW2, OP_G_SSI, OP_SSCONV, OP_SCAN, OP_GATE, OP_G_SSO };
 __device__ __forceinline__ void phase_decode(int ph, int& layer, int& op) {
     if (ph == 0) { layer = 0; op = OP_P0; return; }
-    if (ph <= 9) { layer = 0; const int r = ph - 1; op = r == 0 ? OP_NORM1 : r == 1 ? OP_G_LAT : r == 2 ? OP_FIN1 : r == 3 ? OP_G_QKV : r == 4 ? OP_FIN2 : r == 5 ? OP_ATTN : r == 6 ? OP_G_WO : r == 7 ? OP_G_FF1 : OP_G_FF2; }
-    else if (ph <= 14) { layer = 1; const int r = ph - 10; op = r == 0 ? OP_G_PW1 : r == 1 ? OP_DWCONV : r == 2 ? OP_G_PW2 : r == 3 ? OP_G_FF1 : OP_G_FF2; }
-    else if (ph <= 21) { layer = 2; const int r = ph - 15; op = r == 0 ? OP_G_SSI : r == 1 ? OP_SSCONV : r == 2 ? OP_SCAN : r == 3 ? OP_GATE : r == 4 ? OP_G_SSO : r == 5 ? OP_G_FF1 : OP_G_FF2; }
-    else { layer = 3; const int r = ph - 22; op = r == 0 ? OP_G_LAT : r == 1 ? OP_FIN1 : r == 2 ? OP_G_QKV : r == 3 ? OP_FIN2 : r == 4 ? OP_ATTN : r == 5 ? OP_G_WO : r == 6 ? OP_G_FF1 : OP_G_FF2; }
+    if (ph <= 8) { layer = 0; const int r = ph - 1; op = r == 0 ? OP_NORM1 : r == 1 ? OP_G_LAT : r == 2 ? OP_G_QKV : r == 3 ? OP_FIN2 : r == 4 ? OP_ATTN : r == 5 ? OP_G_WO : r == 6 ? OP_G_FF1 : OP_G_FF2; }
+    else if (ph <= 13) { layer = 1; const int r = ph - 9; op = r == 0 ? OP_G_PW1 : r == 1 ? OP_DWCONV : r == 2 ? OP_G_PW2 : r == 3 ? OP_G_FF1 : OP_G_FF2; }
+    else if (ph <= 20) { layer = 2; const int r = ph - 14; op = r == 0 ? OP_G_SSI : r == 1 ? OP_SSCONV : r == 2 ? OP_SCAN : r == 3 ? OP_GATE : r == 4 ? OP_G_SSO : r == 5 ? OP_G_FF1 : OP_G_FF2; }
+    else { layer = 3; const int r = ph - 21; op = r == 0 ? OP_G_LAT : r == 1 ? OP_G_QKV : r == 2 ? OP_FIN2 : r == 3 ? OP_ATTN : r == 4 ? OP_G_WO : r == 5 ? OP_G_FF1 : OP_G_FF2; }
 }
 struct MArgs { const float* in[38]; float* out; unsigned char* ws; int ph_lo, ph_hi; };
 constexpr int PTAB_OFF = PTAB_OFF_C;
@@ -1197,19 +1354,20 @@
         case OP_NORM2: { unsigned char* ws = WSP; float* x = OUTP;
             rp_normmod(F, x, x, INP(I_GN2) + layer * 1024, (const float*)(ws + WS_MODS) + (size_t)layer * 5 * 6144, 3072, 4096, (bf16*)(ws + WS_H)); } break;
         case OP_G_LAT: { unsigned char* ws = WSP; pg8::Gemm g{(const bf16*)(ws + WS_H), (const bf16*)(ws + W_MLA + j * MLA_WB + MW_CAT), T, 768, 1024}; pg8::StaticOrder S; S.init(T, 2 * 768, F.G, F.bx);
-            const int s_ = 2 * layer; pg8::EpiF32<1> E{(float*)(ws + A_LAT), 768, layer == 0 ? nullptr : (const float*)(ws + WS_STAT) + s_ * 8192, layer == 0 ? nullptr : (const float*)(ws + WS_SW) + (size_t)s_ * 5 * 5632}; pg8::gemm_phase<pg8::EpiF32<1>, pg8::StaticOrder, true, true, true>(F.lds, g, S, E, F.wave); } break;
-        case OP_FIN1: { unsigned char* ws = WSP; rp_mla_fin1(F, (const float*)(ws + A_LAT), INP(I_GQ) + j * 384, INP(I_GKV) + j * 256, (bf16*)(ws + A_QN), (bf16*)(ws + WS_CKV + j * CKV_B), OUTP, j); } break;
+            const int s_ = 2 * layer; pg8::EpiLat E{(float*)(ws + A_LAT), layer == 0 ? nullptr : (const float*)(ws + WS_STAT) + s_ * 8192, layer == 0 ? nullptr : (const float*)(ws + WS_SW) + (size_t)s_ * 5 * 5632,
+                (bf16*)(ws + A_QN), (bf16*)(ws + WS_CKV + j * CKV_B), INP(I_GQ) + j * 384, INP(I_GKV) + j * 256, (float*)(ws + WS_STQ) + j * T, (float*)(ws + WS_STKV) + j * (T + NCTX)};
+            pg8::gemm_phase<pg8::EpiLat, pg8::StaticOrder, true, true, true>(F.lds, g, S, E, F.wave); } break;
         case OP_G_QKV: {
 #pragma unroll 1
             for (int w = 0; w < 2; ++w) {
                 unsigned char* ws = WSP; unsigned char* wm = ws + W_MLA + j * MLA_WB;
                 pg8::Gemm g = w == 0 ? pg8::Gemm{(const bf16*)(ws + A_QN), (const bf16*)(wm + MW_UQ), T, 1536, 384} : pg8::Gemm{(const bf16*)(ws + WS_CKV + j * CKV_B), (const bf16*)(wm + MW_UKV), T + NCTX, 2048, 256};
                 pg8::StaticOrder S; S.init(g.M, g.N, F.G, w == 0 ? F.bx : (int)((F.bx + 64) % F.G));
-                pg8::EpiBf16P E{w == 0 ? (bf16*)(ws + A_QRAW) : (bf16*)(ws + A_KVRAW), g.N};
+                pg8::EpiBf16P E{w == 0 ? (bf16*)(ws + A_QRAW) : (bf16*)(ws + A_KVRAW), g.N, w == 0 ? (const float*)(ws + WS_STQ) + j * T : (const float*)(ws + WS_STKV) + j * (T + NCTX), w == 0 ? 1.f / 384 : 1.f / 256};
                 pg8::gemm_phase<pg8::EpiBf16P, pg8::StaticOrder, true, true>(F.lds, g, S, E, F.wave);
             } } break;
         case OP_FIN2: { unsigned char* ws = WSP; rp_mla_fin2(F, (const bf16*)(ws + A_QRAW), (const bf16*)(ws + A_KVRAW), (const float*)(ws + A_LAT), INP(I_CKPE) + (size_t)j * 8192, INP(I_GQN) + j * 96, INP(I_GKN) + j * 96,
-                                                        (const float*)(ws + WS_ROPE), (bf16*)(ws + A_QB), (bf16*)(ws + A_KB)); } break;
+                                                        (const float*)(ws + WS_ROPE), (bf16*)(ws + A_QB), (bf16*)(ws + A_KB), (const float*)(ws + WS_STKV) + j * (T + NCTX), INP(I_GKV) + j * 256, OUTP, j); } break;
         case OP_ATTN: { unsigned char* ws = WSP; ph_attn(F, (const bf16*)(ws + A_QB), (const bf16*)(ws + A_KB), (const bf16*)(ws + A_KVRAW), (bf16*)(ws + A_AO)); } break;
         case OP_G_WO: case OP_G_PW2: case OP_G_SSO: case OP_G_FF2: {
             unsigned char* ws = WSP; float* x = OUTP;
@@ -1238,7 +1396,7 @@
         default: break;
         }
 
-        if (ph + 1 < ph_hi) xcd_barrier(bar);
+        if (ph + 1 < ph_hi) { F.lane = olane(); xcd_barrier_work(bar, F, ph); }
 
     }
 }
```

Result: faster. 1.573 ms (-2.5%).
